# Optimization experiments

Measured on AMD Instinct MI355X. Metric: run time of the kernel, lower is better.

## Reference

```python
"""Hybrid diffusion / flow-matching backbone layer over latent tokens with an un-noised context prefix.

Inputs:
  x      (BATCH, SEQ, D_MODEL)      noisy latent tokens, flattened grid of width GRID_W
  c      (BATCH, D_MODEL)           per-sample conditioning (timestep + pooled condition)
  ctx    (BATCH, CTX_LEN, D_MODEL)  context tokens (no grid, no position)
  c_ctx  (D_MODEL,)                 learned modulation vector used for context tokens
  per-layer weights stacked on a leading DEPTH axis
Output:
  latent stream (BATCH, SEQ, D_MODEL)

Per layer: sandwich-normed, adaLN-modulated parallel token mixers
(windowed GQA with sinks + 2-D axial rotary, 2-D neighbourhood attention with
relative-position bias) merged by per-channel sigmoid gates and one output
projection; then a sandwich-normed, adaLN-modulated gated ConvFFN.
"""
import jax
import jax.numpy as jnp
from jax import lax

D_MODEL = 2048
BATCH = 4
SEQ = 8192
DEPTH = 1

CTX_LEN = 256
GRID_W = 64
HEAD_DIM = D_MODEL // 16
N_HEADS_A = 8
N_KV_A = 2
GQA_GROUP = N_HEADS_A // N_KV_A
WINDOW = 128
BLOCK = 128
N_HEADS_B = 8
NB_ROWS = 8
NB_COLS = 16
D_FF = ((8 * D_MODEL // 3 + 255) // 256) * 256
CONV_W = 3
ROPE_BASE = 10000.0
EPS = 1e-6
NEG_INF = -1e30

W_QA = N_HEADS_A * HEAD_DIM
W_KA = N_KV_A * HEAD_DIM
W_B = N_HEADS_B * HEAD_DIM
SPLIT_WIDTHS = (W_QA, W_KA, W_KA, W_B, W_B, W_B, D_MODEL, D_MODEL)
SPLIT_POINTS = tuple(sum(SPLIT_WIDTHS[:i + 1]) for i in range(len(SPLIT_WIDTHS) - 1))
D_IN = sum(SPLIT_WIDTHS)


def rms_norm(x, g):
    xf = x.astype(jnp.float32)
    y = xf * lax.rsqrt(jnp.mean(jnp.square(xf), axis=-1, keepdims=True) + EPS)
    return (y * g.astype(jnp.float32)).astype(x.dtype)


def modulate(h, shift, scale):
    return h * (1 + scale) + shift


def axial_rope(t, row, col):
    half = t.shape[-1] // 2

    def rot(ta, pos):
        n = ta.shape[-1] // 2
        inv = ROPE_BASE ** (-jnp.arange(n, dtype=jnp.float32) / n)
        ang = pos.astype(jnp.float32)[:, None] * inv[None, :]
        cos = jnp.cos(ang)[None, :, None, :]
        sin = jnp.sin(ang)[None, :, None, :]
        t1 = ta[..., :n].astype(jnp.float32)
        t2 = ta[..., n:].astype(jnp.float32)
        return jnp.concatenate([t1 * cos - t2 * sin, t2 * cos + t1 * sin], axis=-1).astype(ta.dtype)

    return jnp.concatenate([rot(t[..., :half], row), rot(t[..., half:], col)], axis=-1)


def context_attention(qc, kc, vc, sink):
    b, l, kv, g, d = qc.shape
    s = jnp.einsum('bqkgd,bjkd->bkgqj', qc, kc, preferred_element_type=jnp.float32) * (d ** -0.5)
    if sink is not None:
        sink_col = jnp.broadcast_to(sink.astype(jnp.float32)[None, :, :, None, None], s.shape[:-1] + (1,))
        s = jnp.concatenate([s, sink_col], axis=-1)
    p = jax.nn.softmax(s, axis=-1)
    if sink is not None:
        p = p[..., :-1]
    o = jnp.einsum('bkgqj,bjkd->bqkgd', p.astype(vc.dtype), vc)
    return o.reshape(b, l, kv * g * d)


def window_gqa_latent(q, k, v, kc, vc, sink):
    b, s, _, d = q.shape
    nb = s // BLOCK
    scale = d ** -0.5
    qb = q.reshape(b, nb, BLOCK, N_KV_A, GQA_GROUP, d)

    def band(t):
        tp = jnp.pad(t, ((0, 0), (BLOCK, BLOCK), (0, 0), (0, 0))).reshape(b, nb + 2, BLOCK, N_KV_A, d)
        return jnp.concatenate([tp[:, :-2], tp[:, 1:-1], tp[:, 2:]], axis=2)

    kb, vb = band(k), band(v)
    s_loc = jnp.einsum('bnqkgd,bnjkd->bnkgqj', qb, kb, preferred_element_type=jnp.float32) * scale
    blk = jnp.arange(nb)[:, None, None]
    q_pos = blk * BLOCK + jnp.arange(BLOCK)[None, :, None]
    k_pos = (blk - 1) * BLOCK + jnp.arange(3 * BLOCK)[None, None, :]
    valid = (k_pos >= 0) & (k_pos < s) & (jnp.abs(k_pos - q_pos) <= WINDOW)
    s_loc = jnp.where(valid[None, :, None, None], s_loc, NEG_INF)
    s_ctx = jnp.einsum('bnqkgd,bjkd->bnkgqj', qb, kc, preferred_element_type=jnp.float32) * scale
    sink_col = jnp.broadcast_to(
        sink.reshape(N_KV_A, GQA_GROUP).astype(jnp.float32)[None, None, :, :, None, None],
        s_ctx.shape[:-1] + (1,))
    p = jax.nn.softmax(jnp.concatenate([s_loc, s_ctx, sink_col], axis=-1), axis=-1).astype(v.dtype)
    n_loc = 3 * BLOCK
    n_ctx = kc.shape[1]
    o = (jnp.einsum('bnkgqj,bnjkd->bnqkgd', p[..., :n_loc], vb)
         + jnp.einsum('bnkgqj,bjkd->bnqkgd', p[..., n_loc:n_loc + n_ctx], vc))
    return o.reshape(b, s, N_HEADS_A * d)


def neighbourhood_latent(q, k, v, kc, vc, rpb):
    b, s, h, d = q.shape
    rows = s // GRID_W
    kr = min(NB_ROWS, rows)
    scale = d ** -0.5
    r = jnp.arange(rows)
    row_idx = jnp.clip(r - kr // 2, 0, rows - kr)[:, None] + jnp.arange(kr)[None, :]
    cq = jnp.arange(GRID_W)
    col_start = jnp.clip(cq - NB_COLS // 2, 0, GRID_W - NB_COLS)
    col_valid = (cq[None, :] >= col_start[:, None]) & (cq[None, :] < col_start[:, None] + NB_COLS)
    qg = q.reshape(b, rows, GRID_W, h, d)
    kg = k.reshape(b, rows, GRID_W, h, d)[:, row_idx]
    vg = v.reshape(b, rows, GRID_W, h, d)[:, row_idx]
    s_nb = jnp.einsum('brqhd,brikhd->brhqik', qg, kg, preferred_element_type=jnp.float32) * scale
    dr = row_idx - r[:, None] + (NB_ROWS - 1)
    dc = jnp.clip(cq[None, :] - cq[:, None], -(NB_COLS - 1), NB_COLS - 1) + (NB_COLS - 1)
    bias = rpb[:, dr[:, :, None, None], dc[None, None, :, :]]
    bias = jnp.transpose(bias, (1, 0, 3, 2, 4)).astype(jnp.float32)
    s_nb = jnp.where(col_valid[:, None, :], s_nb + bias[None], NEG_INF)
    n_loc = kr * GRID_W
    s_nb = s_nb.reshape(b, rows, h, GRID_W, n_loc)
    s_ctx = jnp.einsum('brqhd,bjhd->brhqj', qg, kc, preferred_element_type=jnp.float32) * scale
    p = jax.nn.softmax(jnp.concatenate([s_nb, s_ctx], axis=-1), axis=-1).astype(v.dtype)
    p_nb = p[..., :n_loc].reshape(b, rows, h, GRID_W, kr, GRID_W)
    o = (jnp.einsum('brhqik,brikhd->brqhd', p_nb, vg)
         + jnp.einsum('brhqj,bjhd->brqhd', p[..., n_loc:], vc))
    return o.reshape(b, s, h * d)


def mixer_sublayer(h, hc, w_in, sink_a, rpb_b, w_br_a, w_br_b, w_o, need_ctx):
    b, s, _ = h.shape
    l = hc.shape[1]
    t = jnp.arange(s)
    row, col = t // GRID_W, t % GRID_W
    qa, ka, va, qb, kb, vb, ga, gb = jnp.split(h @ w_in, SPLIT_POINTS, axis=-1)
    qa_c, ka_c, va_c, qb_c, kb_c, vb_c, ga_c, gb_c = jnp.split(hc @ w_in, SPLIT_POINTS, axis=-1)

    qa = axial_rope(qa.reshape(b, s, N_HEADS_A, HEAD_DIM), row, col)
    ka = axial_rope(ka.reshape(b, s, N_KV_A, HEAD_DIM), row, col)
    va = va.reshape(b, s, N_KV_A, HEAD_DIM)
    ka_c = ka_c.reshape(b, l, N_KV_A, HEAD_DIM)
    va_c = va_c.reshape(b, l, N_KV_A, HEAD_DIM)
    qb = qb.reshape(b, s, N_HEADS_B, HEAD_DIM)
    kb = kb.reshape(b, s, N_HEADS_B, HEAD_DIM)
    vb = vb.reshape(b, s, N_HEADS_B, HEAD_DIM)
    kb_c = kb_c.reshape(b, l, N_HEADS_B, HEAD_DIM)
    vb_c = vb_c.reshape(b, l, N_HEADS_B, HEAD_DIM)

    oa = window_gqa_latent(qa, ka, va, ka_c, va_c, sink_a)
    ob = neighbourhood_latent(qb, kb, vb, kb_c, vb_c, rpb_b)
    y = (jax.nn.sigmoid(ga) * (oa @ w_br_a) + jax.nn.sigmoid(gb) * (ob @ w_br_b)) @ w_o

    yc = None
    if need_ctx:
        oa_c = context_attention(qa_c.reshape(b, l, N_KV_A, GQA_GROUP, HEAD_DIM), ka_c, va_c,
                                 sink_a.reshape(N_KV_A, GQA_GROUP))
        ob_c = context_attention(qb_c.reshape(b, l, N_HEADS_B, 1, HEAD_DIM), kb_c, vb_c, None)
        yc = (jax.nn.sigmoid(ga_c) * (oa_c @ w_br_a) + jax.nn.sigmoid(gb_c) * (ob_c @ w_br_b)) @ w_o
    return y, yc


def depthwise_conv(u, w, bias):
    pad = CONV_W // 2
    t = u.shape[1]
    up = jnp.pad(u, ((0, 0), (pad, pad), (0, 0)))
    out = bias
    for j in range(CONV_W):
        out = out + up[:, j:j + t] * w[j]
    return out


def conv_ffn(h, w_up, conv_w, conv_b, w_down):
    u = depthwise_conv(h @ w_up, conv_w, conv_b)
    a, g = jnp.split(u, 2, axis=-1)
    return (jax.nn.silu(g) * a) @ w_down


def setup_inputs(seed: int = 0) -> dict:
    key = jax.random.key(seed)
    ks = jax.random.split(key, 20)

    def nrm(k, shape, scale):
        return jax.random.normal(k, shape, jnp.float32) * scale

    def gain(k):
        return 1.0 + nrm(k, (DEPTH, D_MODEL), 0.05)

    return {
        'x': nrm(ks[0], (BATCH, SEQ, D_MODEL), 1.0),
        'c': nrm(ks[1], (BATCH, D_MODEL), 1.0),
        'ctx': nrm(ks[2], (BATCH, CTX_LEN, D_MODEL), 1.0),
        'c_ctx': nrm(ks[3], (D_MODEL,), 1.0),
        'w_mod': nrm(ks[4], (DEPTH, D_MODEL, 6 * D_MODEL), D_MODEL ** -0.5),
        'b_mod': nrm(ks[5], (DEPTH, 6 * D_MODEL), 0.01),
        'g_attn_pre': gain(ks[6]),
        'g_attn_post': gain(ks[7]),
        'g_ffn_pre': gain(ks[8]),
        'g_ffn_post': gain(ks[9]),
        'w_in': nrm(ks[10], (DEPTH, D_MODEL, D_IN), D_MODEL ** -0.5),
        'sink_a': nrm(ks[11], (DEPTH, N_HEADS_A), 1.0),
        'rpb_b': nrm(ks[12], (DEPTH, N_HEADS_B, 2 * NB_ROWS - 1, 2 * NB_COLS - 1), 0.5),
        'w_br_a': nrm(ks[13], (DEPTH, W_QA, D_MODEL), W_QA ** -0.5),
        'w_br_b': nrm(ks[14], (DEPTH, W_B, D_MODEL), W_B ** -0.5),
        'w_o': nrm(ks[15], (DEPTH, D_MODEL, D_MODEL), D_MODEL ** -0.5),
        'w_up': nrm(ks[16], (DEPTH, D_MODEL, 2 * D_FF), D_MODEL ** -0.5),
        'conv_w': nrm(ks[17], (DEPTH, CONV_W, 2 * D_FF), CONV_W ** -0.5),
        'conv_b': nrm(ks[18], (DEPTH, 2 * D_FF), 0.01),
        'w_down': nrm(ks[19], (DEPTH, D_FF, D_MODEL), D_FF ** -0.5),
    }


def reference(x, c, ctx, c_ctx, w_mod, b_mod, g_attn_pre, g_attn_post, g_ffn_pre, g_ffn_post,
              w_in, sink_a, rpb_b, w_br_a, w_br_b, w_o, w_up, conv_w, conv_b, w_down):
    for l in range(DEPTH):
        need_ctx = l < DEPTH - 1
        mod = jax.nn.silu(c) @ w_mod[l] + b_mod[l]
        mod_c = jax.nn.silu(c_ctx) @ w_mod[l] + b_mod[l]
        sh1, sc1, gt1, sh2, sc2, gt2 = [m[:, None, :] for m in jnp.split(mod, 6, axis=-1)]
        csh1, csc1, cgt1, csh2, csc2, cgt2 = jnp.split(mod_c, 6, axis=-1)

        h = modulate(rms_norm(x, g_attn_pre[l]), sh1, sc1)
        hc = modulate(rms_norm(ctx, g_attn_pre[l]), csh1, csc1)
        y, yc = mixer_sublayer(h, hc, w_in[l], sink_a[l], rpb_b[l], w_br_a[l], w_br_b[l], w_o[l], need_ctx)
        x = x + gt1 * rms_norm(y, g_attn_post[l])

        h = modulate(rms_norm(x, g_ffn_pre[l]), sh2, sc2)
        x = x + gt2 * rms_norm(conv_ffn(h, w_up[l], conv_w[l], conv_b[l], w_down[l]), g_ffn_post[l])

        if need_ctx:
            ctx = ctx + cgt1 * rms_norm(yc, g_attn_post[l])
            hc = modulate(rms_norm(ctx, g_ffn_pre[l]), csh2, csc2)
            ctx = ctx + cgt2 * rms_norm(conv_ffn(hc, w_up[l], conv_w[l], conv_b[l], w_down[l]), g_ffn_post[l])
    return x
```

## Files before the change

### kernel.hip

```cpp
#include <hip/hip_runtime.h>
#include <hip/hip_cooperative_groups.h>
#include <cstdio>
#include <cstdint>
namespace cg = cooperative_groups;

#ifndef MK_N_LAUNCHES
#define MK_N_LAUNCHES 1
#endif

#define LAS __attribute__((address_space(3)))
typedef unsigned short bf16_t;
typedef short bf16x8 __attribute__((ext_vector_type(8)));
typedef short s16x4 __attribute__((ext_vector_type(4)));
typedef float f32x4 __attribute__((ext_vector_type(4)));
typedef float f32x2 __attribute__((ext_vector_type(2)));
typedef float f32x16 __attribute__((ext_vector_type(16)));
typedef unsigned u32x4 __attribute__((ext_vector_type(4)));
typedef unsigned u32x2 __attribute__((ext_vector_type(2)));

constexpr int DM = 2048, NBATCH = 4, SEQ = 8192, CTXL = 256;
constexpr int MTOK = NBATCH * SEQ;
constexpr int MCTX = NBATCH * CTXL;
constexpr int MALL = MTOK + MCTX;
constexpr int DIN = 8704, DFF = 5632, DUP = 2 * DFF;
constexpr int C_QA = 0, C_KA = 1024, C_VA = 1280, C_QB = 1536, C_KB = 2560, C_VB = 3584, C_GA = 4608, C_GB = 6656;
constexpr int NMOD = 6 * DM;
constexpr float EPS = 1e-6f;
constexpr float LOG2E = 1.4426950408889634f;
constexpr float QSCALE = 0.08838834764831845f * LOG2E;
constexpr float NEGBIG = -1e30f;

constexpr size_t MiB = 1u << 20;
constexpr size_t WS_BAR = 16384, CTL_ZERO_BYTES = 64 * 1024;
constexpr size_t WS_MOD = 64 * 1024;
constexpr size_t WS_ROPEC = 512 * 1024;
constexpr size_t WS_ROPES = 768 * 1024;
constexpr size_t WS_WIN = 4 * MiB;
constexpr size_t WS_WBA = 38 * MiB;
constexpr size_t WS_WBB = 42 * MiB;
constexpr size_t WS_WO = 46 * MiB;
constexpr size_t WS_WUP = 54 * MiB;
constexpr size_t WS_WDN = 98 * MiB;
constexpr size_t WS_H = 120 * MiB;
constexpr size_t WS_OAB = 252 * MiB;
constexpr size_t WS_QKVG = 380 * MiB;
constexpr size_t WS_Y = 380 * MiB;
constexpr size_t WS_ACT = 508 * MiB;
constexpr size_t WS_HALO = 860 * MiB;
constexpr size_t WS_END = 941 * MiB;

constexpr int LDS_BYTES = 147456;

__device__ __forceinline__ unsigned cvt_pk_bf16(float lo, float hi) { unsigned r; asm volatile("v_cvt_pk_bf16_f32 %0, %1, %2" : "=v"(r) : "v"(lo), "v"(hi)); return r; }
__device__ __forceinline__ float bf_lo(unsigned w) { return __uint_as_float(w << 16); }
__device__ __forceinline__ float bf_hi(unsigned w) { return __uint_as_float(w & 0xffff0000u); }
__device__ __forceinline__ float wave_sum(float v) {
#pragma unroll
    for (int o = 1; o < 64; o <<= 1) v += __shfl_xor(v, o);
    return v;
}
__device__ __forceinline__ float sigmoidf_(float x) { return __builtin_amdgcn_rcpf(1.0f + __builtin_amdgcn_exp2f(-x * LOG2E)); }
template <int CTRL> __device__ __forceinline__ float dppf(float old, float src) {
    return __int_as_float(__builtin_amdgcn_update_dpp(__float_as_int(old), __float_as_int(src), CTRL, 0xf, 0xf, false));
}


#define XB_TMO      128
#define XB_XCNT(j)  (256  + 64 * (j))
#define XB_XSUB(j)  (1280 + 64 * (j))
#define XB_XGEN(j)  (2304 + 64 * (j))
#define XB_TOP      3328
#define XB_TOPGEN   3392
#define XCD_BAR_WORDS 3456
#define XB_SPIN_CAP (1u << 18)
__device__ __forceinline__ unsigned xb_ld(unsigned* p)              { return __hip_atomic_load(p, __ATOMIC_RELAXED, __HIP_MEMORY_SCOPE_AGENT); }
__device__ __forceinline__ unsigned xb_add(unsigned* p, unsigned v) { return __hip_atomic_fetch_add(p, v, __ATOMIC_RELAXED, __HIP_MEMORY_SCOPE_AGENT); }
__device__ __forceinline__ unsigned xb_xcc_id() { return (unsigned)__builtin_amdgcn_s_getreg((3 << 11) | 20) & 0xFu; }
#define XB_SPIN(cond, bar) do { unsigned _sp = 0; while (cond) { __builtin_amdgcn_s_sleep(1); \
    if ((++_sp & 255u) == 0u) { if (xb_ld(&(bar)[XB_TMO])) break; if (_sp > XB_SPIN_CAP) { atomicAdd(&(bar)[XB_TMO], 1u); break; } } } } while (0)
struct XcdBarrier { unsigned* bar; unsigned x; volatile LAS unsigned* st; };
__device__ __forceinline__ XcdBarrier xcd_barrier_post(unsigned* bar, volatile LAS unsigned* st) {
    XcdBarrier b; b.bar = bar; b.x = xb_xcc_id(); b.st = st;
    if (threadIdx.x == 0) (void)xb_add(&bar[XB_XCNT(b.x)], 1u);
    return b;
}
__device__ __forceinline__ void xcd_barrier_complete(unsigned* bar, unsigned x, unsigned& nloc, unsigned& nx) {
    const unsigned G = gridDim.x * gridDim.y * gridDim.z;
    unsigned sum, cnt, mine, sp = 0u;
    for (;;) {
        sum = 0u; cnt = 0u; mine = 0u;
#pragma unroll
        for (unsigned j = 0; j < 16; ++j) { const unsigned c = xb_ld(&bar[XB_XCNT(j)]); sum += c; cnt += (c > 0u) ? 1u : 0u; mine = (j == x) ? c : mine; }
        if (sum == G) break;
        __builtin_amdgcn_s_sleep(1);
        if ((++sp & 255u) == 0u) { if (xb_ld(&bar[XB_TMO])) break; if (sp > XB_SPIN_CAP) { atomicAdd(&bar[XB_TMO], 1u); break; } }
    }
    nloc = mine > 0u ? mine : 1u; nx = cnt > 0u ? cnt : 1u;
}
__device__ __forceinline__ void xcd_barrier(const XcdBarrier& b) {
    asm volatile("s_waitcnt vmcnt(0)" ::: "memory");
    __syncthreads();
    if (threadIdx.x == 0) {
        unsigned* bar = b.bar;
        __builtin_amdgcn_s_waitcnt(0);
        unsigned nloc = b.st[0], nx = b.st[1];
        if (nloc == 0u) { xcd_barrier_complete(bar, b.x, nloc, nx); b.st[0] = nloc; b.st[1] = nx; }
        const unsigned old = xb_add(&bar[XB_XSUB(b.x)], 1u);
        const unsigned gen = old / nloc;
        if (old + 1u == (gen + 1u) * nloc) {
            __builtin_amdgcn_fence(__ATOMIC_RELEASE, "agent");
            asm volatile("s_waitcnt vmcnt(0)" ::: "memory");
            const unsigned og = xb_add(&bar[XB_TOP], 1u);
            const unsigned tg = og / nx;
            if (og + 1u == (tg + 1u) * nx) xb_add(&bar[XB_TOPGEN], 1u);
            else XB_SPIN(xb_ld(&bar[XB_TOPGEN]) == tg, bar);
            __builtin_amdgcn_fence(__ATOMIC_ACQUIRE, "agent");
            xb_add(&bar[XB_XGEN(b.x)], 1u);
            asm volatile("s_waitcnt vmcnt(0)" ::: "memory");
        } else {
            XB_SPIN(xb_ld(&bar[XB_XGEN(b.x)]) == gen, bar);
            __builtin_amdgcn_fence(__ATOMIC_ACQUIRE, "agent");
            asm volatile("s_waitcnt vmcnt(0)" ::: "memory");
        }
    }
    __syncthreads();
}

namespace pg8 {
constexpr int BM = 256, BK = 64, HALF = 128, HTB = HALF * BK * 2, STAGE_BYTES = 8 * HTB, NXCD = 8, WGM = 8;
__host__ __device__ __forceinline__ int lds_byte(int r, int c) { const int st = (r >> 4) * 2 + (c >> 5), rr = r & 15, cc = c & 31, ob = rr * 64 + cc * 2; return st * 1024 + (ob ^ (((ob >> 9) & 1) << 5)); }
__host__ __device__ __forceinline__ void stage_rc(int b, int& R, int& C) { const int st = b / 1024, sb = b % 1024, swz = sb ^ (((sb >> 9) & 1) << 5); R = (st >> 1) * 16 + swz / 64; C = (st & 1) * 32 + (swz % 64) / 2; }
__host__ __device__ __forceinline__ int perm32(int rho) { const int n = rho >> 4, i = rho & 15; return 8 * (i >> 2) + 4 * n + (i & 3); }

struct Unit { int pm, pn, seg; };
struct Gemm { const bf16_t* A; const bf16_t* Bt; int lda, ldb, K; const bf16_t* A2; const bf16_t* Bt2; };

struct Order {
    int nM, nN, nwg, G, c, extra, twoseg;
    __device__ void init(int nM_, int nN_, int G_, int c_, int extra_, int twoseg_ = 0) { nM = nM_; nN = nN_; nwg = nM * nN; G = G_; c = c_; extra = extra_; twoseg = twoseg_; }
    __device__ bool next(int i, Unit& u) const {
        u.seg = twoseg ? (i & 1) : 0; if (twoseg) i >>= 1;
        const long L = (long)i * G + c; if (L >= nwg + extra) return false;
        if (L >= nwg) { const int idx = (int)L - nwg, k = idx % 10; u.pm = 128 + idx / 10; u.pn = k < 2 ? 4 + k : 8 + k; return true; }
        int wgid = (int)L; { const int q = nwg / NXCD, r = nwg % NXCD, xcd = wgid % NXCD, off = wgid / NXCD; wgid = (xcd < r ? xcd * (q + 1) : r * (q + 1) + (xcd - r) * q) + off; }
        const int nig = WGM * nN, gid = wgid / nig, fm = gid * WGM, gsz = (nM - fm) < WGM ? (nM - fm) : WGM;
        u.pm = fm + ((wgid % nig) % gsz); u.pn = (wgid % nig) / gsz; return true;
    }
};

typedef f32x4 Acc[2][2][4][2];

struct EpiBf16 {
    static constexpr bool PERM = true;
    __device__ __forceinline__ static bool keep_acc(const Unit&) { return false; }
    bf16_t* O; int ldc;
    __device__ __forceinline__ void operator()(Acc& acc, const Unit& u, int wr, int wc, int fr, int fq) const {
        const int row0 = u.pm * BM + wr * 64 + fr, col0 = u.pn * BM + wc * 32 + 8 * fq;
#pragma unroll
        for (int ai = 0; ai < 2; ++ai)
#pragma unroll
            for (int m = 0; m < 4; ++m) { bf16_t* rowp = O + (size_t)(row0 + ai * HALF + m * 16) * ldc + col0;
#pragma unroll
                for (int bj = 0; bj < 2; ++bj) { const f32x4 v0 = acc[ai][bj][m][0], v1 = acc[ai][bj][m][1];
                    u32x4 w; w.x = cvt_pk_bf16(v0[0], v0[1]); w.y = cvt_pk_bf16(v0[2], v0[3]); w.z = cvt_pk_bf16(v1[0], v1[1]); w.w = cvt_pk_bf16(v1[2], v1[3]);
                    *(u32x4*)(rowp + bj * HALF) = w; } }
    }
};

struct EpiQKV {
    static constexpr bool PERM = true;
    __device__ __forceinline__ static bool keep_acc(const Unit&) { return false; }
    bf16_t* O; const float* rc; const float* rs;
    __device__ __forceinline__ void operator()(Acc& acc, const Unit& u, int wr, int wc, int fr, int fq) const {
        const int pn = u.pn; int mode = 0;
        if (pn <= 4) mode = (u.pm < 128) ? 1 : 0; else if (pn >= 6 && pn <= 9) mode = 2; else if (pn >= 18) mode = 3;
        const float qs = (pn < 4 || mode == 2) ? QSCALE : 1.0f;
        const int row0 = u.pm * BM + wr * 64 + fr, col0 = pn * BM + wc * 32 + 8 * fq;
        const int ridx = 16 * (wc & 1) + 4 * fq;
        f32x4 cq[2][4], sq[2][4];
#pragma unroll
        for (int ai = 0; ai < 2; ++ai)
#pragma unroll
            for (int m = 0; m < 4; ++m) { cq[ai][m] = (f32x4){1.f, 1.f, 1.f, 1.f}; sq[ai][m] = (f32x4){0.f, 0.f, 0.f, 0.f};
                if (mode == 1) { const int t = (row0 + ai * HALF + m * 16) & (SEQ - 1); const int pos = (wc >> 1) ? (t & 63) : (t >> 6); cq[ai][m] = *(const f32x4*)(rc + pos * 32 + ridx); sq[ai][m] = *(const f32x4*)(rs + pos * 32 + ridx); } }
#pragma unroll
        for (int ai = 0; ai < 2; ++ai)
#pragma unroll
            for (int m = 0; m < 4; ++m) { const int row = row0 + ai * HALF + m * 16; bf16_t* rowp = O + (size_t)row * DIN + col0;
                const f32x4 c4 = cq[ai][m], s4 = sq[ai][m];
#pragma unroll
                for (int bj = 0; bj < 2; ++bj) { f32x4 v0 = acc[ai][bj][m][0], v1 = acc[ai][bj][m][1];
                    if (mode == 1) { const f32x4 o0 = v0 * c4 - v1 * s4, o1 = v1 * c4 + v0 * s4; v0 = o0 * qs; v1 = o1 * qs; }
                    else if (mode == 2) { v0 = v0 * qs; v1 = v1 * qs; }
                    else if (mode == 3) {
#pragma unroll
                        for (int e = 0; e < 4; ++e) { v0[e] = sigmoidf_(v0[e]); v1[e] = sigmoidf_(v1[e]); } }
                    u32x4 w; w.x = cvt_pk_bf16(v0[0], v0[1]); w.y = cvt_pk_bf16(v0[2], v0[3]); w.z = cvt_pk_bf16(v1[0], v1[1]); w.w = cvt_pk_bf16(v1[2], v1[3]);
                    *(u32x4*)(rowp + bj * HALF) = w; } }
    }
};

struct EpiBranch2 {
    static constexpr bool PERM = true;
    __device__ __forceinline__ static bool keep_acc(const Unit& u) { return u.seg == 0; }
    bf16_t* Z; const bf16_t* GA; const bf16_t* GB;
    __device__ __forceinline__ void operator()(Acc& acc, const Unit& u, int wr, int wc, int fr, int fq) const {
        const int row0 = u.pm * BM + wr * 64 + fr, col0 = u.pn * BM + wc * 32 + 8 * fq;
        if (u.seg == 0) {
#pragma unroll
            for (int ai = 0; ai < 2; ++ai)
#pragma unroll
                for (int m = 0; m < 4; ++m) { const size_t ro = (size_t)(row0 + ai * HALF + m * 16) * DIN + col0;
#pragma unroll
                    for (int bj = 0; bj < 2; ++bj) { const u32x4 ga = *(const u32x4*)(GA + ro + bj * HALF), gb = *(const u32x4*)(GB + ro + bj * HALF);
                        f32x4 r0, r1;
                        r0[0] = bf_lo(ga.x) * __builtin_amdgcn_rcpf(fmaxf(bf_lo(gb.x), 1e-20f)); r0[1] = bf_hi(ga.x) * __builtin_amdgcn_rcpf(fmaxf(bf_hi(gb.x), 1e-20f));
                        r0[2] = bf_lo(ga.y) * __builtin_amdgcn_rcpf(fmaxf(bf_lo(gb.y), 1e-20f)); r0[3] = bf_hi(ga.y) * __builtin_amdgcn_rcpf(fmaxf(bf_hi(gb.y), 1e-20f));
                        r1[0] = bf_lo(ga.z) * __builtin_amdgcn_rcpf(fmaxf(bf_lo(gb.z), 1e-20f)); r1[1] = bf_hi(ga.z) * __builtin_amdgcn_rcpf(fmaxf(bf_hi(gb.z), 1e-20f));
                        r1[2] = bf_lo(ga.w) * __builtin_amdgcn_rcpf(fmaxf(bf_lo(gb.w), 1e-20f)); r1[3] = bf_hi(ga.w) * __builtin_amdgcn_rcpf(fmaxf(bf_hi(gb.w), 1e-20f));
                        acc[ai][bj][m][0] *= r0; acc[ai][bj][m][1] *= r1; } }
        } else {
            u32x4 gq[2][4][2];
#pragma unroll
            for (int ai = 0; ai < 2; ++ai)
#pragma unroll
                for (int m = 0; m < 4; ++m)
#pragma unroll
                    for (int bj = 0; bj < 2; ++bj) gq[ai][m][bj] = *(const u32x4*)(GB + (size_t)(row0 + ai * HALF + m * 16) * DIN + col0 + bj * HALF);
#pragma unroll
            for (int ai = 0; ai < 2; ++ai)
#pragma unroll
                for (int m = 0; m < 4; ++m) { const int row = row0 + ai * HALF + m * 16; bf16_t* zp = Z + (size_t)row * DM + col0;
#pragma unroll
                    for (int bj = 0; bj < 2; ++bj) { f32x4 v0 = acc[ai][bj][m][0], v1 = acc[ai][bj][m][1];
                        const u32x4 g = gq[ai][m][bj];
                        v0[0] *= fmaxf(bf_lo(g.x), 1e-20f); v0[1] *= fmaxf(bf_hi(g.x), 1e-20f); v0[2] *= fmaxf(bf_lo(g.y), 1e-20f); v0[3] *= fmaxf(bf_hi(g.y), 1e-20f);
                        v1[0] *= fmaxf(bf_lo(g.z), 1e-20f); v1[1] *= fmaxf(bf_hi(g.z), 1e-20f); v1[2] *= fmaxf(bf_lo(g.w), 1e-20f); v1[3] *= fmaxf(bf_hi(g.w), 1e-20f);
                        u32x4 w; w.x = cvt_pk_bf16(v0[0], v0[1]); w.y = cvt_pk_bf16(v0[2], v0[3]); w.z = cvt_pk_bf16(v1[0], v1[1]); w.w = cvt_pk_bf16(v1[2], v1[3]);
                        *(u32x4*)(zp + bj * HALF) = w; } }
        }
    }
};

struct EpiUp {
    static constexpr bool PERM = true;
    __device__ __forceinline__ static bool keep_acc(const Unit&) { return false; }
    bf16_t* ACT; bf16_t* HALO; const float* cw; const float* cb;
    __device__ __forceinline__ void operator()(Acc& acc, const Unit& u, int wr, int wc, int fr, int fq) const {
        const int cc = wc * 32 + 8 * fq, acol = u.pn * HALF + cc;
        f32x4 cwa[2][4], cwg[2][4];
#pragma unroll
        for (int n = 0; n < 2; ++n) { const int ca = acol + 4 * n, cg_ = DFF + acol + 4 * n;
            cwa[n][0] = *(const f32x4*)(cw + ca); cwa[n][1] = *(const f32x4*)(cw + DUP + ca); cwa[n][2] = *(const f32x4*)(cw + 2 * DUP + ca); cwa[n][3] = *(const f32x4*)(cb + ca);
            cwg[n][0] = *(const f32x4*)(cw + cg_); cwg[n][1] = *(const f32x4*)(cw + DUP + cg_); cwg[n][2] = *(const f32x4*)(cw + 2 * DUP + cg_); cwg[n][3] = *(const f32x4*)(cb + cg_); }
#pragma unroll
        for (int ai = 0; ai < 2; ++ai) { const int chunk = u.pm * 4 + ai * 2 + wr;
            if (fr < 2 || fr >= 14) { const int slot = fr < 2 ? fr : fr - 12;
                bf16_t* hp = HALO + ((size_t)(chunk * 4 + slot) * DUP + u.pn * BM + cc);
#pragma unroll
                for (int bj = 0; bj < 2; ++bj) { const f32x4 v0 = fr < 2 ? acc[ai][bj][0][0] : acc[ai][bj][3][0], v1 = fr < 2 ? acc[ai][bj][0][1] : acc[ai][bj][3][1];
                    u32x4 w; w.x = cvt_pk_bf16(v0[0], v0[1]); w.y = cvt_pk_bf16(v0[2], v0[3]); w.z = cvt_pk_bf16(v1[0], v1[1]); w.w = cvt_pk_bf16(v1[2], v1[3]);
                    *(u32x4*)(hp + bj * HALF) = w; } } }
#pragma unroll
        for (int n = 0; n < 2; ++n) {
            const f32x4 wa0 = cwa[n][0], wa1 = cwa[n][1], wa2 = cwa[n][2], ba = cwa[n][3];
            const f32x4 wg0 = cwg[n][0], wg1 = cwg[n][1], wg2 = cwg[n][2], bg = cwg[n][3];
#pragma unroll
            for (int k = 0; k < 4; ++k)
#pragma unroll
                for (int ai = 0; ai < 2; ++ai) {
                    float ra[4], rg[4], pa[4], pg[4], na[4], ng[4];
#pragma unroll
                    for (int m = 0; m < 4; ++m) { ra[m] = acc[ai][0][m][n][k]; rg[m] = acc[ai][1][m][n][k]; }
#pragma unroll
                    for (int m = 0; m < 4; ++m) {
                        const float oa = m > 0 ? dppf<0x121>(ra[m - 1], ra[m - 1]) : 0.f, og = m > 0 ? dppf<0x121>(rg[m - 1], rg[m - 1]) : 0.f;
                        pa[m] = dppf<0x111>(oa, ra[m]); pg[m] = dppf<0x111>(og, rg[m]);
                        const float qa = m < 3 ? dppf<0x12F>(ra[m + 1], ra[m + 1]) : 0.f, qg = m < 3 ? dppf<0x12F>(rg[m + 1], rg[m + 1]) : 0.f;
                        na[m] = dppf<0x101>(qa, ra[m]); ng[m] = dppf<0x101>(qg, rg[m]);
                    }
#pragma unroll
                    for (int m = 0; m < 4; ++m) {
                        const float va = ba[k] + wa0[k] * pa[m] + wa1[k] * ra[m] + wa2[k] * na[m];
                        const float vg = bg[k] + wg0[k] * pg[m] + wg1[k] * rg[m] + wg2[k] * ng[m];
                        acc[ai][0][m][n][k] = va * vg * sigmoidf_(vg);
                    }
                }
        }
        const int row0 = u.pm * BM + wr * 64 + fr;
#pragma unroll
        for (int ai = 0; ai < 2; ++ai)
#pragma unroll
            for (int m = 0; m < 4; ++m) { const f32x4 v0 = acc[ai][0][m][0], v1 = acc[ai][0][m][1];
                u32x4 w; w.x = cvt_pk_bf16(v0[0], v0[1]); w.y = cvt_pk_bf16(v0[2], v0[3]); w.z = cvt_pk_bf16(v1[0], v1[1]); w.w = cvt_pk_bf16(v1[2], v1[3]);
                *(u32x4*)(ACT + (size_t)(row0 + ai * HALF + m * 16) * DFF + acol) = w; }
    }
};

template <class Epi, class Sched, bool ALIGN_EPI, bool SP2>
__device__ __forceinline__ void gemm_phase(LAS unsigned char* lds, const Gemm g, const Sched& S, const Epi& E) {
    int tid = threadIdx.x; asm volatile("" : "+v"(tid));
    const int wid = __builtin_amdgcn_readfirstlane(tid >> 6), lane = tid & 63, wr = wid >> 2, wc = wid & 3, fr = lane & 15, fq = lane >> 4;
    const int K = g.K, nt = K / BK;
    unsigned voffA[2], voffB[2];
#pragma unroll
    for (int i = 0; i < 2; ++i) { int R, C; stage_rc(tid * 16 + i * 8192, R, C); const int Rb = Epi::PERM ? ((R & ~31) + perm32(R & 31)) : R;
        voffA[i] = (unsigned)(R * g.lda + C) * 2u; voffB[i] = (unsigned)(Rb * g.ldb + C) * 2u; }
    const size_t kstep = (size_t)(BK * 2);
    const size_t hA = (size_t)HALF * g.lda * 2, hB = (size_t)HALF * g.ldb * 2;
    const size_t tA = 2 * hA, tB = 2 * hB;
    const unsigned ldsw = (unsigned)wid * 1024u;
    const int aoff = lds_byte(wr * 64 + fr, fq * 8), boff = lds_byte(wc * 32 + fr, fq * 8);
#define PG8_SA(b, h) (((b) * 2 + (h)) * HTB)
#define PG8_SB(b, h) ((4 + (b) * 2 + (h)) * HTB)
#define PG8_STAGE(bufoff, gbase, voff) do { _Pragma("unroll") for (int _i = 0; _i < 2; ++_i) \
        __builtin_amdgcn_global_load_lds((const unsigned*)((const char*)(gbase) + (voff)[_i]), (LAS unsigned*)(lds + (bufoff) + ldsw + _i * 8192), 16, 0, 0); } while (0)
#define PG8_LDA(dst, b, h) do { _Pragma("unroll") for (int m = 0; m < 4; ++m) _Pragma("unroll") for (int k = 0; k < 2; ++k) dst[m][k] = *(const LAS bf16x8*)(lds + PG8_SA(b, h) + aoff + m * 2048 + k * 1024); } while (0)
#define PG8_LDB(dst, b, h) do { _Pragma("unroll") for (int n = 0; n < 2; ++n) _Pragma("unroll") for (int k = 0; k < 2; ++k) dst[n][k] = *(const LAS bf16x8*)(lds + PG8_SB(b, h) + boff + n * 2048 + k * 1024); } while (0)
#define PG8_MMA(ai, bj, At, Bt) do { __builtin_amdgcn_s_setprio(1); _Pragma("unroll") for (int m = 0; m < 4; ++m) _Pragma("unroll") for (int n = 0; n < 2; ++n) _Pragma("unroll") for (int k = 0; k < 2; ++k) \
        acc[ai][bj][m][n] = __builtin_amdgcn_mfma_f32_16x16x32_bf16(Bt[n][k], At[m][k], acc[ai][bj][m][n], 0, 0, 0); __builtin_amdgcn_s_setprio(0); } while (0)
#define PG8_WAIT_V(n) asm volatile("s_waitcnt vmcnt(" #n ")" ::: "memory")
#define PG8_WAIT_L(n) asm volatile("s_waitcnt lgkmcnt(" #n ")" ::: "memory")
#define PG8_BAR __builtin_amdgcn_s_barrier()
#define PG8_SCHED __builtin_amdgcn_sched_barrier(0)
    Unit cur, nxt; int ui = 0;
    if (!S.next(0, cur)) return;
    Acc acc;
#pragma unroll
    for (int a = 0; a < 2; ++a)
#pragma unroll
        for (int b = 0; b < 2; ++b)
#pragma unroll
            for (int m = 0; m < 4; ++m)
#pragma unroll
                for (int n = 0; n < 2; ++n) acc[a][b][m][n] = (f32x4){0.f, 0.f, 0.f, 0.f};
    bf16x8 At[4][2], B0[2][2], B1[2][2];
    const char* cA = (const char*)(cur.seg ? g.A2 : g.A) + (size_t)cur.pm * tA; const char* cB = (const char*)(cur.seg ? g.Bt2 : g.Bt) + (size_t)cur.pn * tB;
    if constexpr (SP2) {
        PG8_STAGE(PG8_SB(0, 0), cB, voffB); PG8_STAGE(PG8_SB(0, 1), cB + hB, voffB); PG8_STAGE(PG8_SA(0, 0), cA, voffA); PG8_STAGE(PG8_SA(0, 1), cA + hA, voffA);
        if (wr == 1) PG8_BAR;
        PG8_WAIT_V(2); PG8_BAR;
        PG8_STAGE(PG8_SB(1, 0), cB + kstep, voffB); PG8_STAGE(PG8_SA(1, 0), cA + kstep, voffA); PG8_STAGE(PG8_SB(1, 1), cB + hB + kstep, voffB);
        PG8_WAIT_V(6); PG8_BAR;
    } else {
        PG8_STAGE(PG8_SB(0, 0), cB, voffB); PG8_STAGE(PG8_SA(0, 0), cA, voffA); PG8_STAGE(PG8_SB(0, 1), cB + hB, voffB); PG8_STAGE(PG8_SA(0, 1), cA + hA, voffA);
        if (wr == 1) PG8_BAR;
        PG8_WAIT_V(4); PG8_BAR;
        PG8_STAGE(PG8_SB(1, 0), cB + kstep, voffB); PG8_STAGE(PG8_SA(1, 0), cA + kstep, voffA); PG8_STAGE(PG8_SB(1, 1), cB + hB + kstep, voffB);
        PG8_WAIT_V(6); PG8_BAR;
    }
    for (;;) {
        const bool has_next = S.next(ui + 1, nxt);
        const char* nA = has_next ? (const char*)(nxt.seg ? g.A2 : g.A) + (size_t)nxt.pm * tA : cA; const char* nB = has_next ? (const char*)(nxt.seg ? g.Bt2 : g.Bt) + (size_t)nxt.pn * tB : cB;
        for (int t = 0; t < nt; t += 2) {
            const bool last = (t == nt - 2);
            const char* a1 = cA + (size_t)(t + 1) * kstep;
            const char* a2 = last ? nA : cA + (size_t)(t + 2) * kstep; const char* b2 = last ? nB : cB + (size_t)(t + 2) * kstep;
            const char* a3 = a2 + kstep; const char* b3 = b2 + kstep;
            if constexpr (SP2) {
            PG8_LDB(B0, 0, 0); PG8_LDB(B1, 0, 1); PG8_SCHED; PG8_LDA(At, 0, 0); PG8_STAGE(PG8_SA(1, 1), a1 + hA, voffA);
            PG8_WAIT_V(8); PG8_WAIT_L(0); PG8_BAR; PG8_MMA(0, 0, At, B0); PG8_MMA(0, 1, At, B1); PG8_BAR; PG8_SCHED;
            PG8_LDA(At, 0, 1); PG8_STAGE(PG8_SB(0, 0), b2, voffB); PG8_STAGE(PG8_SB(0, 1), b2 + hB, voffB); PG8_STAGE(PG8_SA(0, 0), a2, voffA);
            PG8_WAIT_V(8); PG8_WAIT_L(0); PG8_BAR; PG8_MMA(1, 0, At, B0); PG8_MMA(1, 1, At, B1); PG8_BAR; PG8_SCHED;
            PG8_LDB(B0, 1, 0); PG8_LDB(B1, 1, 1); PG8_SCHED; PG8_LDA(At, 1, 0); PG8_STAGE(PG8_SA(0, 1), a2 + hA, voffA);
            PG8_WAIT_V(8); PG8_WAIT_L(0); PG8_BAR; PG8_MMA(0, 0, At, B0); PG8_MMA(0, 1, At, B1); PG8_BAR; PG8_SCHED;
            PG8_LDA(At, 1, 1); PG8_STAGE(PG8_SB(1, 0), b3, voffB); PG8_STAGE(PG8_SB(1, 1), b3 + hB, voffB); PG8_STAGE(PG8_SA(1, 0), a3, voffA);
            PG8_WAIT_V(8); PG8_WAIT_L(0); PG8_BAR; PG8_MMA(1, 0, At, B0); PG8_MMA(1, 1, At, B1); PG8_BAR; PG8_SCHED;
            } else {
            PG8_LDB(B0, 0, 0); PG8_SCHED; PG8_LDA(At, 0, 0); PG8_STAGE(PG8_SA(1, 1), a1 + hA, voffA);
            PG8_WAIT_L(8); PG8_BAR; PG8_WAIT_L(0); PG8_MMA(0, 0, At, B0); PG8_BAR; PG8_SCHED;
            PG8_LDB(B1, 0, 1); PG8_STAGE(PG8_SB(0, 0), b2, voffB);
            PG8_BAR; PG8_WAIT_L(0); PG8_MMA(0, 1, At, B1); PG8_BAR;
            PG8_LDA(At, 0, 1); PG8_STAGE(PG8_SA(0, 0), a2, voffA);
            PG8_BAR; PG8_WAIT_L(0); PG8_MMA(1, 0, At, B0); PG8_BAR; PG8_SCHED;
            PG8_STAGE(PG8_SB(0, 1), b2 + hB, voffB);
            PG8_WAIT_V(6); PG8_BAR; PG8_MMA(1, 1, At, B1); PG8_BAR;
            PG8_LDB(B0, 1, 0); PG8_SCHED; PG8_LDA(At, 1, 0); PG8_STAGE(PG8_SA(0, 1), a2 + hA, voffA);
            PG8_WAIT_L(8); PG8_BAR; PG8_WAIT_L(0); PG8_MMA(0, 0, At, B0); PG8_BAR; PG8_SCHED;
            PG8_LDB(B1, 1, 1); PG8_STAGE(PG8_SB(1, 0), b3, voffB);
            PG8_BAR; PG8_WAIT_L(0); PG8_MMA(0, 1, At, B1); PG8_BAR;
            PG8_LDA(At, 1, 1); PG8_STAGE(PG8_SA(1, 0), a3, voffA);
            PG8_BAR; PG8_WAIT_L(0); PG8_MMA(1, 0, At, B0); PG8_BAR; PG8_SCHED;
            PG8_STAGE(PG8_SB(1, 1), b3 + hB, voffB);
            PG8_WAIT_V(6); PG8_BAR; PG8_MMA(1, 1, At, B1); PG8_BAR;
            }
        }
        if constexpr (ALIGN_EPI) { if (wr == 0) PG8_BAR; }
        E(acc, cur, wr, wc, fr, fq);
        if (!has_next) break;
        if (!Epi::keep_acc(cur))
#pragma unroll
        for (int a = 0; a < 2; ++a)
#pragma unroll
            for (int b = 0; b < 2; ++b)
#pragma unroll
                for (int m = 0; m < 4; ++m)
#pragma unroll
                    for (int n = 0; n < 2; ++n) acc[a][b][m][n] = (f32x4){0.f, 0.f, 0.f, 0.f};
        cur = nxt; cA = nA; cB = nB; ++ui;
        if constexpr (ALIGN_EPI) { if (wr == 1) PG8_BAR; }
    }
    PG8_WAIT_V(0);
    if constexpr (!ALIGN_EPI) { if (wr == 0) PG8_BAR; }
    PG8_BAR;
#undef PG8_SA
#undef PG8_SB
#undef PG8_STAGE
#undef PG8_LDA
#undef PG8_LDB
#undef PG8_MMA
#undef PG8_WAIT_V
#undef PG8_WAIT_L
#undef PG8_BAR
#undef PG8_SCHED
}
}

namespace att {
constexpr int SHM_V = 16384, SHM_K = 16384;
constexpr int OFF_V = 0, OFF_K = 3 * SHM_V, OFF_WS = OFF_K + 3 * SHM_K, OFF_TBL = OFF_WS + 8 * 256 + 1024;
#define KSWZ(row, colB) ((row) * 256 + ((colB) ^ (((row) & 7) << 4)))
#define SBAR() __builtin_amdgcn_sched_barrier(0)
__device__ __forceinline__ int crow(int r, int hi) { return (r & 3) + 8 * (r >> 2) + 4 * hi; }
__device__ __forceinline__ int v_st(int k, int c) { const int kk = (k & ~0xC) | ((k & 4) << 1) | ((k & 8) >> 1); return ((kk >> 3) * 4 + (c >> 5)) * 512 + ((kk & 7) * 32 + (c & 31)) * 2; }
__device__ __forceinline__ int v_rd_base(int lane) { return ((lane & 3) << 3) | (((lane >> 2) & 3) << 6) | (((lane >> 4) & 1) << 5) | (((lane >> 5) & 1) << 8); }
constexpr int v_rd_off(int d0, int ks, int half) { return d0 * 512 + ks * 4096 + half * 2048; }
template <int OFF> __device__ __forceinline__ s16x4 tr_read(int vb) {
    s16x4 r; asm volatile("ds_read_b64_tr_b16 %0, %1 offset:%2" : "=&v"(r) : "v"(vb), "i"(OFF) : "memory"); return r;
}
#define PK(L, H) (bf16x8){L[0], L[1], L[2], L[3], H[0], H[1], H[2], H[3]}
struct VFrag { s16x4 l0, h0, l1, h1, l2, h2, l3, h3; };
template <int D0> __device__ __forceinline__ void pv_reads(VFrag& f, int vb) {
    f.l0 = tr_read<v_rd_off(D0, 0, 0)>(vb); f.h0 = tr_read<v_rd_off(D0, 0, 1)>(vb); f.l1 = tr_read<v_rd_off(D0, 1, 0)>(vb); f.h1 = tr_read<v_rd_off(D0, 1, 1)>(vb);
    f.l2 = tr_read<v_rd_off(D0, 2, 0)>(vb); f.h2 = tr_read<v_rd_off(D0, 2, 1)>(vb); f.l3 = tr_read<v_rd_off(D0, 3, 0)>(vb); f.h3 = tr_read<v_rd_off(D0, 3, 1)>(vb);
}
__device__ __forceinline__ void pv_mma(f32x16& od, const VFrag& f, bf16x8 pa0, bf16x8 pa1, bf16x8 pa2, bf16x8 pa3) {
    od = __builtin_amdgcn_mfma_f32_32x32x16_bf16(pa0, PK(f.l0, f.h0), od, 0, 0, 0);
    od = __builtin_amdgcn_mfma_f32_32x32x16_bf16(pa1, PK(f.l1, f.h1), od, 0, 0, 0);
    od = __builtin_amdgcn_mfma_f32_32x32x16_bf16(pa2, PK(f.l2, f.h2), od, 0, 0, 0);
    od = __builtin_amdgcn_mfma_f32_32x32x16_bf16(pa3, PK(f.l3, f.h3), od, 0, 0, 0);
}
__device__ __forceinline__ void pv_all(f32x16 (&o)[4], int vb, bf16x8 pa0, bf16x8 pa1, bf16x8 pa2, bf16x8 pa3) {
    VFrag fa, fb;
    pv_reads<0>(fa, vb); pv_reads<1>(fb, vb);
    asm volatile("s_waitcnt lgkmcnt(8)" ::: "memory"); SBAR(); pv_mma(o[0], fa, pa0, pa1, pa2, pa3); SBAR();
    pv_reads<2>(fa, vb);
    asm volatile("s_waitcnt lgkmcnt(8)" ::: "memory"); SBAR(); pv_mma(o[1], fb, pa0, pa1, pa2, pa3); SBAR();
    pv_reads<3>(fb, vb);
    asm volatile("s_waitcnt lgkmcnt(8)" ::: "memory"); SBAR(); pv_mma(o[2], fa, pa0, pa1, pa2, pa3); SBAR();
    asm volatile("s_waitcnt lgkmcnt(0)" ::: "memory"); SBAR(); pv_mma(o[3], fb, pa0, pa1, pa2, pa3);
}
#undef PK
template <bool ISB>
__device__ __forceinline__ void attn_unit(LAS unsigned char* lds, const bf16_t* __restrict__ QKVG, bf16_t* __restrict__ OAB, const float* __restrict__ sink, const float* __restrict__ rpb,
                                          int b, int hh, int blk) {
    int tid = threadIdx.x; asm volatile("" : "+v"(tid));
    const int wid = __builtin_amdgcn_readfirstlane(tid >> 6), lane = tid & 63, r32 = lane & 31, hi = lane >> 5;
    LAS unsigned char* V_lds = lds + OFF_V; LAS unsigned char* K_lds = lds + OFF_K;
    LAS float* wsc = (LAS float*)(lds + OFF_WS) + wid * 64;
    LAS float* tbl = (LAS float*)(lds + OFF_TBL);
    int qrow0, qcol, kcol, vcol, ocol, nt, lat0;
    int qoff = (wid & 1) * 32 + r32;
    int rq = 0, wlo = 0;
    if (ISB) {
        const int r0 = blk * 4; rq = r0 + (wid >> 1); wlo = min(max(rq - 4, 0), 120);
        const int kr0 = min(max(r0 - 4, 0), 120), kr1 = min(max(r0 + 3 - 4, 0), 120) + 8;
        lat0 = kr0; nt = 4 + (kr1 - kr0);
        qrow0 = b * SEQ + rq * 64 + (wid & 1) * 32; qcol = C_QB + hh * 128; kcol = C_KB + hh * 128; vcol = C_VB + hh * 128; ocol = 1024 + hh * 128;
    } else {
        const int t0 = blk * 64; const int jl0 = t0 >= 128 ? 0 : (128 - t0) / 64; const int jl1 = min(5, (SEQ + 128 - t0) / 64);
        lat0 = jl0; nt = 4 + (jl1 - jl0);
        const int head = hh * 4 + (wid >> 1);
        qrow0 = b * SEQ + t0 + (wid & 1) * 32; qcol = C_QA + head * 128; kcol = C_KA + hh * 128; vcol = C_VA + hh * 128; ocol = head * 128;
    }
    auto tile_row = [&](int i) -> int {
        if (i < 4) return MTOK + b * CTXL + 64 * i;
        if (ISB) return b * SEQ + (lat0 + i - 4) * 64;
        return b * SEQ + blk * 64 - 128 + 64 * (lat0 + i - 4);
    };
    bf16x8 qr[8];
    { const bf16_t* Qw = QKVG + (size_t)(qrow0 + r32) * DIN + qcol + hi * 8;
#pragma unroll
      for (int d0 = 0; d0 < 8; ++d0) qr[d0] = *(const bf16x8*)(Qw + d0 * 16); }
    float m_reg, l_reg;
    if (ISB) { m_reg = NEGBIG; l_reg = 0.f; for (int i = tid; i < 465; i += 512) tbl[i] = rpb[hh * 465 + i] * LOG2E; }
    else { m_reg = sink[hh * 4 + (wid >> 1)] * LOG2E; l_reg = 1.f; }
    f32x16 o[4];
#pragma unroll
    for (int d = 0; d < 4; ++d)
#pragma unroll
        for (int r = 0; r < 16; ++r) o[d][r] = 0.f;
    const int vb0 = (int)(uintptr_t)V_lds + v_rd_base(lane);
    unsigned koff[2], voff[2];
#pragma unroll
    for (int i = 0; i < 2; ++i) { const int g = (i * 8 + wid) * 64 + lane;
        { const int row = g >> 4, c = (g & 15) ^ (row & 7); koff[i] = (unsigned)(row * DIN + c * 8) * 2u; }
        { const int sub = g >> 5, kk = (sub >> 2) * 8 + ((g >> 2) & 7), c = (sub & 3) * 32 + (g & 3) * 8, k = (kk & ~0xC) | ((kk & 4) << 1) | ((kk & 8) >> 1); voff[i] = (unsigned)(k * DIN + c) * 2u; } }
    const unsigned ldsw = (unsigned)wid * 1024u;
    const int kb0 = r32 * 256 + (((0 + hi) ^ (r32 & 7)) << 4), kb1 = r32 * 256 + (((2 + hi) ^ (r32 & 7)) << 4), kb2 = r32 * 256 + (((4 + hi) ^ (r32 & 7)) << 4), kb3 = r32 * 256 + (((6 + hi) ^ (r32 & 7)) << 4);
#define SSTAGE(R0, bb) do { const char* gk_ = (const char*)(QKVG + (size_t)(R0) * DIN + kcol); const char* gv_ = (const char*)(QKVG + (size_t)(R0) * DIN + vcol); \
        _Pragma("unroll") for (int _i = 0; _i < 2; ++_i) { \
            __builtin_amdgcn_global_load_lds((const unsigned*)(gk_ + koff[_i]), (LAS unsigned*)(K_lds + (bb) * SHM_K + ldsw + _i * 8192), 16, 0, 0); \
            __builtin_amdgcn_global_load_lds((const unsigned*)(gv_ + voff[_i]), (LAS unsigned*)(V_lds + (bb) * SHM_V + ldsw + _i * 8192), 16, 0, 0); } } while (0)
#define PK4(P, BASE, OUT) do { unsigned a0 = cvt_pk_bf16(P[BASE + 0], P[BASE + 1]), a1 = cvt_pk_bf16(P[BASE + 2], P[BASE + 3]);   \
    unsigned b0 = cvt_pk_bf16(P[BASE + 4], P[BASE + 5]), b1 = cvt_pk_bf16(P[BASE + 6], P[BASE + 7]);                              \
    auto r0 = __builtin_amdgcn_permlane32_swap(a0, b0, false, false); auto r1 = __builtin_amdgcn_permlane32_swap(a1, b1, false, false); \
    u32x4 w = {r0[0], r1[0], r0[1], r1[1]}; OUT = *reinterpret_cast<bf16x8*>(&w); } while (0)
#define ATT_FINISH(VS) do { \
        float pmax = p0[0]; \
        _Pragma("unroll") for (int r = 1; r < 16; ++r) pmax = fmaxf(pmax, p0[r]); \
        _Pragma("unroll") for (int r = 0; r < 16; ++r) pmax = fmaxf(pmax, p1[r]); \
        { auto rr = __builtin_amdgcn_permlane32_swap(__float_as_uint(pmax), __float_as_uint(pmax), false, false); \
          pmax = fmaxf(__uint_as_float(rr[0]), __uint_as_float(rr[1])); } \
        if (!__all(pmax - m_reg <= 8.0f)) { \
            const float mn = fmaxf(m_reg, pmax); const float alpha = __builtin_amdgcn_exp2f(m_reg - mn); m_reg = mn; l_reg *= alpha; \
            if (hi == 0) wsc[r32] = alpha; asm volatile("s_waitcnt lgkmcnt(0)" ::: "memory"); \
            _Pragma("unroll") for (int r = 0; r < 16; ++r) { const float al = wsc[crow(r, hi)]; \
                _Pragma("unroll") for (int d = 0; d < 4; ++d) o[d][r] *= al; } \
            asm volatile("s_waitcnt lgkmcnt(0)" ::: "memory"); } \
        float ps = 0.f; \
        _Pragma("unroll") for (int r = 0; r < 16; ++r) { p0[r] = __builtin_amdgcn_exp2f(p0[r] - m_reg); ps += p0[r]; } \
        _Pragma("unroll") for (int r = 0; r < 16; ++r) { p1[r] = __builtin_amdgcn_exp2f(p1[r] - m_reg); ps += p1[r]; } \
        { auto rr = __builtin_amdgcn_permlane32_swap(__float_as_uint(ps), __float_as_uint(ps), false, false); \
          ps = __uint_as_float(rr[0]) + __uint_as_float(rr[1]); } \
        l_reg += ps; \
        bf16x8 pa0, pa1, pa2, pa3; \
        PK4(p0, 0, pa0); PK4(p0, 8, pa1); PK4(p1, 0, pa2); PK4(p1, 8, pa3); \
        pv_all(o, vb0 + (VS) * SHM_V, pa0, pa1, pa2, pa3); } while (0)
    SSTAGE(tile_row(0), 0); asm volatile("s_waitcnt vmcnt(0) lgkmcnt(0)" ::: "memory"); __builtin_amdgcn_s_barrier(); asm volatile("" ::: "memory");
    const bool late = wid >= 4; bool pending = false; int bprev = 0;
    f32x16 p0, p1;
#pragma unroll
    for (int r = 0; r < 16; ++r) { p0[r] = 0.f; p1[r] = 0.f; }
    int bb = 0, bn = 1;
    for (int i = 0; i < nt; ++i) {
        if (i + 1 < nt) SSTAGE(tile_row(i + 1), bn);
        if (late && pending) { ATT_FINISH(bprev); pending = false; }
        bool active = true; int dr = 0, mmode = 0;
        if (ISB) { if (i >= 4) { const int kr = lat0 + i - 4; active = (kr >= wlo) && (kr < wlo + 8); dr = kr - rq + 7; } }
        else { if (i >= 4) { const int jl = lat0 + i - 4; mmode = jl == 0 ? 1 : (jl == 4 ? 2 : 0); } }
        if (active) {
#pragma unroll
            for (int r = 0; r < 16; ++r) { p0[r] = 0.f; p1[r] = 0.f; }
            const LAS unsigned char* Ks = K_lds + bb * SHM_K;
#define KADDR(d0) (Ks + (((d0) & 3) == 0 ? kb0 : ((d0) & 3) == 1 ? kb1 : ((d0) & 3) == 2 ? kb2 : kb3) + ((d0) >> 2) * 128)
#define LOADG(F, g) do { F[0] = *(const LAS bf16x8*)(KADDR(2 * (g))); F[1] = *(const LAS bf16x8*)(KADDR(2 * (g)) + 8192); F[2] = *(const LAS bf16x8*)(KADDR(2 * (g) + 1)); F[3] = *(const LAS bf16x8*)(KADDR(2 * (g) + 1) + 8192); } while (0)
#define MMAG(F, g) do { p0 = __builtin_amdgcn_mfma_f32_32x32x16_bf16(F[0], qr[2 * (g)], p0, 0, 0, 0); p1 = __builtin_amdgcn_mfma_f32_32x32x16_bf16(F[1], qr[2 * (g)], p1, 0, 0, 0); \
                p0 = __builtin_amdgcn_mfma_f32_32x32x16_bf16(F[2], qr[2 * (g) + 1], p0, 0, 0, 0); p1 = __builtin_amdgcn_mfma_f32_32x32x16_bf16(F[3], qr[2 * (g) + 1], p1, 0, 0, 0); } while (0)
            { bf16x8 fa[4], fb[4];
              LOADG(fa, 0); LOADG(fb, 1); SBAR();
              MMAG(fa, 0); SBAR(); LOADG(fa, 2); SBAR();
              MMAG(fb, 1); SBAR(); LOADG(fb, 3); SBAR();
              MMAG(fa, 2); SBAR();
              MMAG(fb, 3); SBAR(); }
#undef KADDR
#undef LOADG
#undef MMAG
            int hi4 = 4 * hi; asm volatile("" : "+v"(hi4));
            if (ISB) {
                if (i >= 4) { int qo_ = qoff; asm volatile("" : "+v"(qo_)); const int cs = min(max(qo_ - 8, 0), 48); const LAS float* tb = tbl + dr * 31 + 15 - qo_;
#pragma unroll
                    for (int r = 0; r < 16; ++r) { const int c0 = crow(r, 0) + hi4, c1 = 32 + c0;
                        const float b0 = tb[c0], b1 = tb[c1];
                        p0[r] = ((unsigned)(c0 - cs) < 16u) ? p0[r] + b0 : NEGBIG;
                        p1[r] = ((unsigned)(c1 - cs) < 16u) ? p1[r] + b1 : NEGBIG; } }
            } else {
                int qo_ = qoff; asm volatile("" : "+v"(qo_));
                if (mmode == 1) {
#pragma unroll
                    for (int r = 0; r < 16; ++r) { const int c0 = crow(r, 0) + hi4, c1 = 32 + c0; p0[r] = c0 >= qo_ ? p0[r] : NEGBIG; p1[r] = c1 >= qo_ ? p1[r] : NEGBIG; } }
                else if (mmode == 2) {
#pragma unroll
                    for (int r = 0; r < 16; ++r) { const int c0 = crow(r, 0) + hi4, c1 = 32 + c0; p0[r] = c0 <= qo_ ? p0[r] : NEGBIG; p1[r] = c1 <= qo_ ? p1[r] : NEGBIG; } }
            }
            if (!late) { ATT_FINISH(bb); } else { pending = true; bprev = bb; }
        }
        asm volatile("s_waitcnt vmcnt(0) lgkmcnt(0)" ::: "memory");
        __builtin_amdgcn_s_barrier(); asm volatile("" ::: "memory");
        bb = bb == 2 ? 0 : bb + 1; bn = bn == 2 ? 0 : bn + 1;
    }
    if (late && pending) { ATT_FINISH(bprev); }
#undef ATT_FINISH
#undef PK4
#undef SSTAGE
    if (hi == 0) wsc[r32] = l_reg; asm volatile("s_waitcnt lgkmcnt(0)" ::: "memory");
    bf16_t* Ow = OAB + (size_t)qrow0 * DM + ocol;
#pragma unroll
    for (int r = 0; r < 16; ++r) { const int orow = crow(r, hi); const float rl = __builtin_amdgcn_rcpf(wsc[orow]);
#pragma unroll
        for (int d0 = 0; d0 < 4; ++d0) { const unsigned w = cvt_pk_bf16(o[d0][r] * rl, 0.f); Ow[(size_t)orow * DM + d0 * 32 + r32] = (bf16_t)(w & 0xffffu); } }
    asm volatile("s_waitcnt lgkmcnt(0)" ::: "memory");
    __syncthreads();
}
}

template <int MODE> __device__ __forceinline__ int dest_row(int o) {
    if (MODE == 1) { if (o >= C_VA) return o; const int base = o & ~63, w = o & 63; return base + (w < 32 ? 8 * (w >> 2) + (w & 3) : 8 * ((w - 32) >> 2) + 4 + (w & 3)); }
    if (MODE == 2) { if (o < DFF) return 256 * (o >> 7) + (o & 127); const int q = o - DFF; return 256 * (q >> 7) + 128 + (q & 127); }
    return o;
}
template <int MODE> __device__ __forceinline__ void p0_transpose_item(const float* __restrict__ W, int K, int N, bf16_t* __restrict__ WT, LAS float* scr, int item, int lane) {
    const int nblk = N / 32, kb = item / nblk, nb = item % nblk, k0 = 64 * kb, n0 = 32 * nb;
    float tv[32];
#pragma unroll
    for (int i = 0; i < 32; ++i) { const int kk = 2 * i + (lane >> 5); tv[i] = __builtin_nontemporal_load(W + (size_t)(k0 + kk) * N + n0 + (lane & 31)); }
#pragma unroll
    for (int i = 0; i < 32; ++i) { const int kk = 2 * i + (lane >> 5); scr[kk * 33 + (lane & 31)] = tv[i]; }
    asm volatile("s_waitcnt lgkmcnt(0)" ::: "memory");
    const int c = lane & 7;
#pragma unroll
    for (int j = 0; j < 4; ++j) { const int n = (lane >> 3) + 8 * j; const LAS float* s = scr + (8 * c) * 33 + n;
        u32x4 o; o.x = cvt_pk_bf16(s[0 * 33], s[1 * 33]); o.y = cvt_pk_bf16(s[2 * 33], s[3 * 33]); o.z = cvt_pk_bf16(s[4 * 33], s[5 * 33]); o.w = cvt_pk_bf16(s[6 * 33], s[7 * 33]);
        *(u32x4*)(WT + (size_t)dest_row<MODE>(n0 + n) * K + k0 + 8 * c) = o; }
    asm volatile("s_waitcnt lgkmcnt(0)" ::: "memory");
}

struct Args { const float* in[20]; float* out; unsigned char* ws; int ph_lo, ph_hi; };
enum { I_X = 0, I_C, I_CTX, I_CCTX, I_WMOD, I_BMOD, I_GAPRE, I_GAPOST, I_GFPRE, I_GFPOST, I_WIN, I_SINK, I_RPB, I_WBA, I_WBB, I_WO, I_WUP, I_CONVW, I_CONVB, I_WDN };
constexpr int NPHASE = 11;

__global__ void __launch_bounds__(512, 2) fwd_mega(Args args) {
    extern __shared__ __attribute__((aligned(16))) unsigned char lds_raw[];
    LAS unsigned char* lds = (LAS unsigned char*)lds_raw;
    cg::grid_group grid = cg::this_grid();
    const int tid = threadIdx.x, lane = tid & 63, wave = __builtin_amdgcn_readfirstlane(tid >> 6);
    const int G = gridDim.x, bid = blockIdx.x;
    const int gw = bid * 8 + wave, NGW = G * 8;
    unsigned char* ws = args.ws;
    float* MOD = (float*)(ws + WS_MOD); float* ROPEC = (float*)(ws + WS_ROPEC); float* ROPES = (float*)(ws + WS_ROPES);
    bf16_t* WIN = (bf16_t*)(ws + WS_WIN); bf16_t* WBA = (bf16_t*)(ws + WS_WBA); bf16_t* WBB = (bf16_t*)(ws + WS_WBB); bf16_t* WO = (bf16_t*)(ws + WS_WO);
    bf16_t* WUP = (bf16_t*)(ws + WS_WUP); bf16_t* WDN = (bf16_t*)(ws + WS_WDN);
    bf16_t* H = (bf16_t*)(ws + WS_H); bf16_t* Z = H; bf16_t* F = H;
    bf16_t* OAB = (bf16_t*)(ws + WS_OAB); bf16_t* H2 = OAB;
    bf16_t* QKVG = (bf16_t*)(ws + WS_QKVG); bf16_t* Y = (bf16_t*)(ws + WS_Y); bf16_t* ACT = (bf16_t*)(ws + WS_ACT); bf16_t* HALO = (bf16_t*)(ws + WS_HALO);
    const int lo = args.ph_lo, hi_ph = args.ph_hi;
    volatile LAS unsigned* MISC = (volatile LAS unsigned*)(lds + 131072 + 320);
    if (tid < 32) MISC[tid] = 0u;
    __syncthreads();
    XcdBarrier xbar = xcd_barrier_post((unsigned*)(ws + WS_BAR), MISC + 8);
#ifndef REPMASK
#define REPMASK 0
#endif
#define NREP(k) ((((REPMASK) >> (k)) & 1) ? 2 : 1)
#define IN(k) (lo <= (k) && (k) < hi_ph)
#define SEAM(k) do { if (IN(k) && IN((k) + 1)) xcd_barrier(xbar); } while (0)
    if (args.ph_lo > NPHASE) grid.sync();

    for (int rep_ = 0; rep_ < NREP(0); ++rep_) if (IN(0)) {
        int tid = threadIdx.x; asm volatile("" : "+v"(tid)); const int lane = tid & 63; (void)lane;
        LAS float* sl = (LAS float*)lds;
        LAS float* red = sl + 5 * DM;
        const float* c = args.in[I_C]; const float* cctx = args.in[I_CCTX];
        for (int i = tid; i < 5 * DM; i += 512) { const int b = i / DM, k = i % DM; const float v = b < 4 ? c[b * DM + k] : cctx[k]; sl[i] = v / (1.0f + __expf(-v)); }
        __syncthreads();
        const float* wmod = args.in[I_WMOD]; const float* bmod = args.in[I_BMOD];
        for (int item = bid; item < NMOD / 32; item += G) {
            const int n0 = item * 32, cn = tid & 31, kg = tid >> 5;
            float a0 = 0.f, a1 = 0.f, a2 = 0.f, a3 = 0.f, a4 = 0.f;
            const float* wp = wmod + (size_t)(kg * 128) * NMOD + n0 + cn; const LAS float* sp = sl + kg * 128;
#pragma unroll 32
            for (int kk = 0; kk < 128; ++kk) { const float w = __builtin_nontemporal_load(wp + (size_t)kk * NMOD);
                a0 += sp[kk] * w; a1 += sp[DM + kk] * w; a2 += sp[2 * DM + kk] * w; a3 += sp[3 * DM + kk] * w; a4 += sp[4 * DM + kk] * w; }
            LAS float* rp = red + (kg * 32 + cn) * 5; rp[0] = a0; rp[1] = a1; rp[2] = a2; rp[3] = a3; rp[4] = a4;
            __syncthreads();
            if (tid < 160) { const int b = tid >> 5, cn2 = tid & 31; float s = 0.f;
#pragma unroll
                for (int q = 0; q < 16; ++q) s += red[(q * 32 + cn2) * 5 + b];
                MOD[b * NMOD + n0 + cn2] = s + bmod[n0 + cn2]; }
            __syncthreads();
        }
        for (int i = bid * 512 + tid; i < 128 * 32; i += G * 512) { const int pos = i >> 5, j = i & 31;
            const float inv = powf(10000.0f, -(float)j / 32.0f); const float ang = (float)pos * inv; ROPEC[i] = cosf(ang); ROPES[i] = sinf(ang); }
        __syncthreads();
        LAS float* scr = (LAS float*)(lds + wave * 16384);
        constexpr int I_IN = (DM / 64) * (DIN / 32), I_BR = (1024 / 64) * (DM / 32), I_O = (DM / 64) * (DM / 32), I_UP = (DM / 64) * (DUP / 32), I_DN = (DFF / 64) * (DM / 32);
        constexpr int NITEMS = I_IN + 2 * I_BR + I_O + I_UP + I_DN;
        for (int it = gw; it < NITEMS; it += NGW) {
            int r = it;
            if (r < I_IN) { p0_transpose_item<1>(args.in[I_WIN], DM, DIN, WIN, scr, r, lane); continue; } r -= I_IN;
            if (r < I_BR) { p0_transpose_item<0>(args.in[I_WBA], 1024, DM, WBA, scr, r, lane); continue; } r -= I_BR;
            if (r < I_BR) { p0_transpose_item<0>(args.in[I_WBB], 1024, DM, WBB, scr, r, lane); continue; } r -= I_BR;
            if (r < I_O) { p0_transpose_item<0>(args.in[I_WO], DM, DM, WO, scr, r, lane); continue; } r -= I_O;
            if (r < I_UP) { p0_transpose_item<2>(args.in[I_WUP], DM, DUP, WUP, scr, r, lane); continue; } r -= I_UP;
            p0_transpose_item<0>(args.in[I_WDN], DFF, DM, WDN, scr, r, lane);
        }
        __syncthreads();
    }
    SEAM(0);

    for (int rep_ = 0; rep_ < NREP(1); ++rep_) if (IN(1)) {
        int tid = threadIdx.x; asm volatile("" : "+v"(tid)); const int lane = tid & 63; (void)lane;
        const float* x = args.in[I_X]; const float* ctx = args.in[I_CTX]; const float* g = args.in[I_GAPRE];
#define P1_LOAD(V, R) do { const f32x4* xr_ = (const f32x4*)(srcb + (size_t)(R) * DM) + lane; \
        _Pragma("unroll") for (int j = 0; j < 8; ++j) V[j] = __builtin_nontemporal_load(xr_ + 64 * j); } while (0)
#define P1_PROC(V, R) do { float ss_ = 0.f; \
        _Pragma("unroll") for (int j = 0; j < 8; ++j) ss_ += (V[j].x * V[j].x + V[j].y * V[j].y) + (V[j].z * V[j].z + V[j].w * V[j].w); \
        const float rstd_ = 1.0f / sqrtf(wave_sum(ss_) * (1.0f / DM) + EPS); u32x2* hr_ = (u32x2*)(H + (row0 + (size_t)(R)) * DM) + lane; \
        _Pragma("unroll") for (int j = 0; j < 8; ++j) { const f32x4 hv = (V[j] * rstd_) * PA[j] + PB[j]; \
            u32x2 w; w.x = cvt_pk_bf16(hv.x, hv.y); w.y = cvt_pk_bf16(hv.z, hv.w); hr_[64 * j] = w; } } while (0)
        for (int b = 0; b < 5; ++b) {
            const int nrows = b < 4 ? SEQ : MCTX; const size_t row0 = b < 4 ? (size_t)b * SEQ : (size_t)MTOK;
            const float* srcb = b < 4 ? x + (size_t)b * SEQ * DM : ctx; const float* mb = MOD + b * NMOD;
            f32x4 PA[8], PB[8];
#pragma unroll
            for (int j = 0; j < 8; ++j) { const int col = 4 * (lane + 64 * j); PA[j] = *(const f32x4*)(g + col) * (*(const f32x4*)(mb + DM + col) + 1.0f); PB[j] = *(const f32x4*)(mb + col); }
            f32x4 va[8], vb[8]; int r = gw;
            if (r < nrows) P1_LOAD(va, r);
            for (; r < nrows; r += 2 * NGW) {
                const int r2 = r + NGW, r3 = r2 + NGW;
                if (r2 < nrows) P1_LOAD(vb, r2);
                P1_PROC(va, r);
                if (r3 < nrows) P1_LOAD(va, r3);
                if (r2 < nrows) P1_PROC(vb, r2);
            }
        }
#undef P1_LOAD
#undef P1_PROC
    }
    SEAM(1);

    for (int rep_ = 0; rep_ < NREP(2); ++rep_) if (IN(2)) {
        pg8::Gemm g{H, WIN, DM, DM, DM, H, WIN}; pg8::Order S; S.init(MTOK / 256, DIN / 256, G, bid, 40);
        pg8::EpiQKV E{QKVG, ROPEC, ROPES};
        pg8::gemm_phase<pg8::EpiQKV, pg8::Order, true, true>(lds, g, S, E);
    }
    SEAM(2);

    for (int rep_ = 0; rep_ < NREP(3); ++rep_) if (IN(3)) {
        const float* sink = args.in[I_SINK]; const float* rpb = args.in[I_RPB];
#ifndef ATT_REP
#define ATT_REP 1
#endif
        const int vcu = (G % 8 == 0) ? (bid & 7) * (G >> 3) + (bid >> 3) : bid;
        for (int i0 = 0; i0 * G + vcu < 2048 * ATT_REP; ++i0) { const int i = i0 & 7;
            const int idx = (i >> 1) * G + vcu;
            if (idx >= 1024) continue;
            if (i & 1) { const int b = idx >> 8, h = (idx >> 5) & 7, rb = idx & 31; att::attn_unit<true>(lds, QKVG, OAB, sink, rpb, b, h, rb); }
            else { const int b = idx >> 8, kvh = (idx >> 7) & 1, blk = idx & 127; att::attn_unit<false>(lds, QKVG, OAB, sink, rpb, b, kvh, blk); }
        }
    }
    SEAM(3);

    for (int rep_ = 0; rep_ < NREP(4); ++rep_) if (IN(4)) {
        pg8::Gemm g{OAB, WBA, DM, 1024, 1024, OAB + 1024, WBB}; pg8::Order S; S.init(MTOK / 256, DM / 256, G, bid, 0, 1);
        pg8::EpiBranch2 E{Z, QKVG + C_GA, QKVG + C_GB};
        pg8::gemm_phase<pg8::EpiBranch2, pg8::Order, true, true>(lds, g, S, E);
    }
    SEAM(4);

    for (int rep_ = 0; rep_ < NREP(5); ++rep_) if (IN(5)) {
        pg8::Gemm g{Z, WO, DM, DM, DM, Z, WO}; pg8::Order S; S.init(MTOK / 256, DM / 256, G, bid, 0);
        pg8::EpiBf16 E{Y, DM};
        pg8::gemm_phase<pg8::EpiBf16, pg8::Order, true, true>(lds, g, S, E);
    }
    SEAM(5);

    for (int rep_ = 0; rep_ < NREP(6); ++rep_) if (IN(6)) {
        int tid = threadIdx.x; asm volatile("" : "+v"(tid)); const int lane = tid & 63; (void)lane;
        const float* x = args.in[I_X]; const float* gpost = args.in[I_GAPOST]; const float* gpre = args.in[I_GFPRE];
#define P6_LOAD(VX, VY, M) do { const f32x4* xr_ = (const f32x4*)(x + (size_t)(M) * DM) + lane; const u32x2* yr_ = (const u32x2*)(Y + (size_t)(M) * DM) + lane; \
        _Pragma("unroll") for (int j = 0; j < 8; ++j) VY[j] = yr_[64 * j]; \
        _Pragma("unroll") for (int j = 0; j < 8; ++j) VX[j] = __builtin_nontemporal_load(xr_ + 64 * j); } while (0)
#define P6_PROC(VX, VY, M) do { float ss_ = 0.f; \
        _Pragma("unroll") for (int j = 0; j < 8; ++j) { const float y0 = bf_lo(VY[j].x), y1 = bf_hi(VY[j].x), y2 = bf_lo(VY[j].y), y3 = bf_hi(VY[j].y); ss_ += (y0 * y0 + y1 * y1) + (y2 * y2 + y3 * y3); } \
        const float rstd_ = 1.0f / sqrtf(wave_sum(ss_) * (1.0f / DM) + EPS); float s2_ = 0.f; \
        _Pragma("unroll") for (int j = 0; j < 8; ++j) { \
            const f32x4 yv = {bf_lo(VY[j].x), bf_hi(VY[j].x), bf_lo(VY[j].y), bf_hi(VY[j].y)}; \
            VX[j] = VX[j] + A1[j] * (yv * rstd_); \
            s2_ += (VX[j].x * VX[j].x + VX[j].y * VX[j].y) + (VX[j].z * VX[j].z + VX[j].w * VX[j].w); } \
        const float rstd2_ = 1.0f / sqrtf(wave_sum(s2_) * (1.0f / DM) + EPS); u32x2* hr_ = (u32x2*)(H2 + (size_t)(M) * DM) + lane; \
        _Pragma("unroll") for (int j = 0; j < 8; ++j) { const f32x4 hv = (VX[j] * rstd2_) * A2[j] + B2[j]; \
            u32x2 w; w.x = cvt_pk_bf16(hv.x, hv.y); w.y = cvt_pk_bf16(hv.z, hv.w); hr_[64 * j] = w; } } while (0)
        for (int b = 0; b < NBATCH; ++b) {
            const float* mb = MOD + b * NMOD; const int mend = (b + 1) * SEQ;
            f32x4 A1[8], A2[8], B2[8];
#pragma unroll
            for (int j = 0; j < 8; ++j) { const int col = 4 * (lane + 64 * j);
                A1[j] = *(const f32x4*)(mb + 2 * DM + col) * *(const f32x4*)(gpost + col);
                A2[j] = *(const f32x4*)(gpre + col) * (*(const f32x4*)(mb + 4 * DM + col) + 1.0f); B2[j] = *(const f32x4*)(mb + 3 * DM + col); }
            f32x4 xa[8]; u32x2 ya[8];
            for (int m = b * SEQ + gw; m < mend; m += NGW) { P6_LOAD(xa, ya, m); P6_PROC(xa, ya, m); }
        }
#undef P6_LOAD
#undef P6_PROC
    }
    SEAM(6);

    for (int rep_ = 0; rep_ < NREP(7); ++rep_) if (IN(7)) {
        pg8::Gemm g{H2, WUP, DM, DM, DM, H2, WUP}; pg8::Order S; S.init(MTOK / 256, DUP / 256, G, bid, 0);
        pg8::EpiUp E{ACT, HALO, args.in[I_CONVW], args.in[I_CONVB]};
        pg8::gemm_phase<pg8::EpiUp, pg8::Order, true, true>(lds, g, S, E);
    }
    SEAM(7);

    for (int rep_ = 0; rep_ < NREP(8); ++rep_) if (IN(8)) {
        int tid = threadIdx.x; asm volatile("" : "+v"(tid)); const int lane = tid & 63; (void)lane;
        const float* cw = args.in[I_CONVW]; const float* cb = args.in[I_CONVB];
        constexpr int NC8 = DFF / 8;
        const int total = 512 * 2 * NC8;
        for (int it = bid * 512 + tid; it < total; it += G * 512) {
            const int cg8 = it % NC8, rs = it / NC8, side = rs & 1, k = rs >> 1;
            const int c0 = cg8 * 8, dcol = 256 * (c0 >> 7) + (c0 & 127);
            const bf16_t* hk = HALO + (size_t)k * 4 * DUP;
            u32x4 ma, mg, za, zg, pa, pg; const u32x4 zero = {0u, 0u, 0u, 0u};
            if (side == 0) {
                if ((k & 127) == 0) { ma = zero; mg = zero; } else { const bf16_t* hm = hk - 4 * DUP + 3 * DUP; ma = *(const u32x4*)(hm + dcol); mg = *(const u32x4*)(hm + dcol + 128); }
                za = *(const u32x4*)(hk + dcol); zg = *(const u32x4*)(hk + dcol + 128);
                pa = *(const u32x4*)(hk + DUP + dcol); pg = *(const u32x4*)(hk + DUP + dcol + 128);
            } else {
                ma = *(const u32x4*)(hk + 2 * DUP + dcol); mg = *(const u32x4*)(hk + 2 * DUP + dcol + 128);
                za = *(const u32x4*)(hk + 3 * DUP + dcol); zg = *(const u32x4*)(hk + 3 * DUP + dcol + 128);
                if ((k & 127) == 127) { pa = zero; pg = zero; } else { const bf16_t* hn = hk + 4 * DUP; pa = *(const u32x4*)(hn + dcol); pg = *(const u32x4*)(hn + dcol + 128); }
            }
            float res[8];
#pragma unroll
            for (int e = 0; e < 8; ++e) {
                const unsigned wm_a = ma[e >> 1], wz_a = za[e >> 1], wp_a = pa[e >> 1], wm_g = mg[e >> 1], wz_g = zg[e >> 1], wp_g = pg[e >> 1];
                const float am = (e & 1) ? bf_hi(wm_a) : bf_lo(wm_a), az = (e & 1) ? bf_hi(wz_a) : bf_lo(wz_a), ap = (e & 1) ? bf_hi(wp_a) : bf_lo(wp_a);
                const float gm = (e & 1) ? bf_hi(wm_g) : bf_lo(wm_g), gz = (e & 1) ? bf_hi(wz_g) : bf_lo(wz_g), gp = (e & 1) ? bf_hi(wp_g) : bf_lo(wp_g);
                const int ca = c0 + e, cgc = DFF + c0 + e;
                const float va = cb[ca] + cw[ca] * am + cw[DUP + ca] * az + cw[2 * DUP + ca] * ap;
                const float vg = cb[cgc] + cw[cgc] * gm + cw[DUP + cgc] * gz + cw[2 * DUP + cgc] * gp;
                res[e] = va * vg * sigmoidf_(vg);
            }
            u32x4 w; w.x = cvt_pk_bf16(res[0], res[1]); w.y = cvt_pk_bf16(res[2], res[3]); w.z = cvt_pk_bf16(res[4], res[5]); w.w = cvt_pk_bf16(res[6], res[7]);
            const int row = k * 64 + (side ? 63 : 0);
            *(u32x4*)(ACT + (size_t)row * DFF + c0) = w;
        }
    }
    SEAM(8);

    for (int rep_ = 0; rep_ < NREP(9); ++rep_) if (IN(9)) {
        pg8::Gemm g{ACT, WDN, DFF, DFF, DFF, ACT, WDN}; pg8::Order S; S.init(MTOK / 256, DM / 256, G, bid, 0);
        pg8::EpiBf16 E{F, DM};
        pg8::gemm_phase<pg8::EpiBf16, pg8::Order, true, true>(lds, g, S, E);
    }
    SEAM(9);

    for (int rep_ = 0; rep_ < NREP(10); ++rep_) if (IN(10)) {
        int tid = threadIdx.x; asm volatile("" : "+v"(tid)); const int lane = tid & 63; (void)lane;
        const float* gpost = args.in[I_GFPOST]; const float* gpost1 = args.in[I_GAPOST]; const float* x = args.in[I_X];
#define PA_LOAD(VX, VY, VF, M) do { const f32x4* xr_ = (const f32x4*)(x + (size_t)(M) * DM) + lane; const u32x2* yr_ = (const u32x2*)(Y + (size_t)(M) * DM) + lane; const u32x2* fr_ = (const u32x2*)(F + (size_t)(M) * DM) + lane; \
        _Pragma("unroll") for (int j = 0; j < 8; ++j) VY[j] = yr_[64 * j]; \
        _Pragma("unroll") for (int j = 0; j < 8; ++j) VF[j] = fr_[64 * j]; \
        _Pragma("unroll") for (int j = 0; j < 8; ++j) VX[j] = __builtin_nontemporal_load(xr_ + 64 * j); } while (0)
#define PA_PROC(VX, VY, VF, M) do { float ss_ = 0.f, sy_ = 0.f; \
        _Pragma("unroll") for (int j = 0; j < 8; ++j) { const float y0 = bf_lo(VY[j].x), y1 = bf_hi(VY[j].x), y2 = bf_lo(VY[j].y), y3 = bf_hi(VY[j].y); sy_ += (y0 * y0 + y1 * y1) + (y2 * y2 + y3 * y3); } \
        _Pragma("unroll") for (int j = 0; j < 8; ++j) { const float y0 = bf_lo(VF[j].x), y1 = bf_hi(VF[j].x), y2 = bf_lo(VF[j].y), y3 = bf_hi(VF[j].y); ss_ += (y0 * y0 + y1 * y1) + (y2 * y2 + y3 * y3); } \
        const float rstdy_ = 1.0f / sqrtf(wave_sum(sy_) * (1.0f / DM) + EPS); \
        const float rstd_ = 1.0f / sqrtf(wave_sum(ss_) * (1.0f / DM) + EPS); \
        f32x4* orow_ = (f32x4*)(args.out + (size_t)(M) * DM) + lane; \
        _Pragma("unroll") for (int j = 0; j < 8; ++j) { \
            const f32x4 yv = {bf_lo(VY[j].x), bf_hi(VY[j].x), bf_lo(VY[j].y), bf_hi(VY[j].y)}; \
            const f32x4 fv = {bf_lo(VF[j].x), bf_hi(VF[j].x), bf_lo(VF[j].y), bf_hi(VF[j].y)}; \
            const f32x4 x1 = VX[j] + A1[j] * (yv * rstdy_); \
            __builtin_nontemporal_store(x1 + A3[j] * (fv * rstd_), orow_ + 64 * j); } } while (0)
        for (int b = 0; b < NBATCH; ++b) {
            const float* mb = MOD + b * NMOD; const int mend = (b + 1) * SEQ;
            f32x4 A1[8], A3[8];
#pragma unroll
            for (int j = 0; j < 8; ++j) { const int col = 4 * (lane + 64 * j);
                A1[j] = *(const f32x4*)(mb + 2 * DM + col) * *(const f32x4*)(gpost1 + col);
                A3[j] = *(const f32x4*)(mb + 5 * DM + col) * *(const f32x4*)(gpost + col); }
            f32x4 xa[8]; u32x2 ya[8], fa[8];
            for (int m = b * SEQ + gw; m < mend; m += NGW) { PA_LOAD(xa, ya, fa, m); PA_PROC(xa, ya, fa, m); }
        }
#undef PA_LOAD
#undef PA_PROC
    }
#undef IN
#undef SEAM
}

extern "C" void kernel_launch(void* const* d_in, const int* in_sizes, int n_in, void* d_out, int out_size, void* d_ws, size_t ws_size, hipStream_t stream) {
    static int grid = 0;
    if (grid == 0) {
        if (n_in != 20 || in_sizes[0] != MTOK * DM || out_size != MTOK * DM || ws_size < WS_END) {
            fprintf(stderr, "kernel_launch: unexpected shapes: n_in %d in0 %d out %d ws %zu (need >= %zu)\n", n_in, n_in > 0 ? in_sizes[0] : -1, out_size, ws_size, (size_t)WS_END); grid = -1; return; }
        int dev = 0, cus = 0, per_cu = 0;
        if (hipGetDevice(&dev) != hipSuccess || hipDeviceGetAttribute(&cus, hipDeviceAttributeMultiprocessorCount, dev) != hipSuccess) { fprintf(stderr, "kernel_launch: device query failed\n"); grid = -1; return; }
        if (hipFuncSetAttribute((const void*)fwd_mega, hipFuncAttributeMaxDynamicSharedMemorySize, LDS_BYTES) != hipSuccess) { fprintf(stderr, "kernel_launch: hipFuncSetAttribute failed\n"); grid = -1; return; }
        if (hipOccupancyMaxActiveBlocksPerMultiprocessor(&per_cu, (const void*)fwd_mega, 512, LDS_BYTES) != hipSuccess || per_cu < 1) { fprintf(stderr, "kernel_launch: occupancy query says %d\n", per_cu); per_cu = 1; }
        (void)hipGetLastError();
        grid = cus * 1;
        if (grid != 256) fprintf(stderr, "kernel_launch: note: %d CUs\n", cus);
    }
    if (grid < 0) return;
    if (hipMemsetAsync(d_ws, 0, CTL_ZERO_BYTES, stream) != hipSuccess) { fprintf(stderr, "kernel_launch: memset failed\n"); return; }
    Args a{};
    for (int i = 0; i < 20; ++i) a.in[i] = (const float*)d_in[i];
    a.out = (float*)d_out; a.ws = (unsigned char*)d_ws;
#if MK_N_LAUNCHES == 1
    a.ph_lo = 0; a.ph_hi = NPHASE;
    void* kargs[] = {&a};
    hipError_t e = hipLaunchCooperativeKernel((const void*)fwd_mega, dim3(grid), dim3(512), kargs, LDS_BYTES, stream);
    if (e != hipSuccess) fprintf(stderr, "kernel_launch: cooperative launch failed: %s (grid %d)\n", hipGetErrorString(e), grid);
#else
    for (int p = 0; p < NPHASE; ++p) { a.ph_lo = p; a.ph_hi = p + 1;
        hipLaunchKernelGGL(fwd_mega, dim3(grid), dim3(512), LDS_BYTES, stream, a);
        const hipError_t le = hipPeekAtLastError(); if (le != hipSuccess) { fprintf(stderr, "kernel_launch: launch %d failed: %s\n", p, hipGetErrorName(le)); break; } }
#endif
}
```

Baseline: 4.301 ms.

## Quantize FFN up-projection GEMM to int8 with per-row and per-column scales

Converts the ConvFFN up-projection GEMM from bf16 MFMA to int8 MFMA (16x16x64 i8). Activations are quantized per token with an absmax scale in the pre-FFN norm phase, and weights are quantized per output column in phase 0/1 using a column-max pass with atomics. The epilogue dequantizes the int32 accumulators with the row and column scales before the conv/SwiGLU. This halves operand bandwidth and doubles MFMA throughput for the largest GEMM, at the cost of int8 quantization error and extra weight-quantization work inside the timed kernel.

```diff
diff --git a/kernel.hip b/kernel.hip
--- a/kernel.hip
+++ b/kernel.hip
@@ -17,6 +17,7 @@
 typedef float f32x16 __attribute__((ext_vector_type(16)));
 typedef unsigned u32x4 __attribute__((ext_vector_type(4)));
 typedef unsigned u32x2 __attribute__((ext_vector_type(2)));
+typedef int i32x4 __attribute__((ext_vector_type(4)));
 
 constexpr int DM = 2048, NBATCH = 4, SEQ = 8192, CTXL = 256;
 constexpr int MTOK = NBATCH * SEQ;
@@ -35,6 +36,9 @@
 constexpr size_t WS_MOD = 64 * 1024;
 constexpr size_t WS_ROPEC = 512 * 1024;
 constexpr size_t WS_ROPES = 768 * 1024;
+constexpr size_t WS_SA = 1 * MiB;
+constexpr size_t WS_SB = 1 * MiB + 256 * 1024;
+constexpr size_t WS_CM = 1 * MiB + 512 * 1024;
 constexpr size_t WS_WIN = 4 * MiB;
 constexpr size_t WS_WBA = 38 * MiB;
 constexpr size_t WS_WBB = 42 * MiB;
@@ -58,6 +62,15 @@
 #pragma unroll
     for (int o = 1; o < 64; o <<= 1) v += __shfl_xor(v, o);
     return v;
+}
+__device__ __forceinline__ float wave_max(float v) {
+#pragma unroll
+    for (int o = 1; o < 64; o <<= 1) v = fmaxf(v, __shfl_xor(v, o));
+    return v;
+}
+__device__ __forceinline__ unsigned pack_i8x4(float a, float b, float c, float d) {
+    const int ia = __float2int_rn(a), ib = __float2int_rn(b), ic = __float2int_rn(c), id = __float2int_rn(d);
+    return (unsigned)(ia & 0xff) | ((unsigned)(ib & 0xff) << 8) | ((unsigned)(ic & 0xff) << 16) | ((unsigned)(id & 0xff) << 24);
 }
 __device__ __forceinline__ float sigmoidf_(float x) { return __builtin_amdgcn_rcpf(1.0f + __builtin_amdgcn_exp2f(-x * LOG2E)); }
 template <int CTRL> __device__ __forceinline__ float dppf(float old, float src) {
@@ -151,7 +164,7 @@
 typedef f32x4 Acc[2][2][4][2];
 
 struct EpiBf16 {
-    static constexpr bool PERM = true;
+    static constexpr bool PERM = true, I8 = false; typedef f32x4 AccT;
     __device__ __forceinline__ static bool keep_acc(const Unit&) { return false; }
     bf16_t* O; int ldc;
     __device__ __forceinline__ void operator()(Acc& acc, const Unit& u, int wr, int wc, int fr, int fq) const {
@@ -168,7 +181,7 @@
 };
 
 struct EpiQKV {
-    static constexpr bool PERM = true;
+    static constexpr bool PERM = true, I8 = false; typedef f32x4 AccT;
     __device__ __forceinline__ static bool keep_acc(const Unit&) { return false; }
     bf16_t* O; const float* rc; const float* rs;
     __device__ __forceinline__ void operator()(Acc& acc, const Unit& u, int wr, int wc, int fr, int fq) const {
@@ -201,7 +214,7 @@
 };
 
 struct EpiBranch2 {
-    static constexpr bool PERM = true;
+    static constexpr bool PERM = true, I8 = false; typedef f32x4 AccT;
     __device__ __forceinline__ static bool keep_acc(const Unit& u) { return u.seg == 0; }
     bf16_t* Z; const bf16_t* GA; const bf16_t* GB;
     __device__ __forceinline__ void operator()(Acc& acc, const Unit& u, int wr, int wc, int fr, int fq) const {
@@ -243,16 +256,33 @@
 };
 
 struct EpiUp {
-    static constexpr bool PERM = true;
+    static constexpr bool PERM = true, I8 = true; typedef f32x4 AccT;
     __device__ __forceinline__ static bool keep_acc(const Unit&) { return false; }
-    bf16_t* ACT; bf16_t* HALO; const float* cw; const float* cb;
+    bf16_t* ACT; bf16_t* HALO; const float* cw; const float* cb; const float* SA; const float* SB;
     __device__ __forceinline__ void operator()(Acc& acc, const Unit& u, int wr, int wc, int fr, int fq) const {
-        const int cc = wc * 32 + 8 * fq, acol = u.pn * HALF + cc;
-        f32x4 cwa[2][4], cwg[2][4];
-#pragma unroll
-        for (int n = 0; n < 2; ++n) { const int ca = acol + 4 * n, cg_ = DFF + acol + 4 * n;
-            cwa[n][0] = *(const f32x4*)(cw + ca); cwa[n][1] = *(const f32x4*)(cw + DUP + ca); cwa[n][2] = *(const f32x4*)(cw + 2 * DUP + ca); cwa[n][3] = *(const f32x4*)(cb + ca);
-            cwg[n][0] = *(const f32x4*)(cw + cg_); cwg[n][1] = *(const f32x4*)(cw + DUP + cg_); cwg[n][2] = *(const f32x4*)(cw + 2 * DUP + cg_); cwg[n][3] = *(const f32x4*)(cb + cg_); }
+        int cc = wc * 32 + 8 * fq; asm volatile("" : "+v"(cc));
+        const int acol = u.pn * HALF + cc;
+        {
+          f32x4 sb[2][2];
+#pragma unroll
+          for (int bj = 0; bj < 2; ++bj)
+#pragma unroll
+              for (int n = 0; n < 2; ++n) sb[bj][n] = *(const f32x4*)(SB + u.pn * BM + bj * HALF + cc + 4 * n);
+#pragma unroll
+          for (int ai = 0; ai < 2; ++ai)
+#pragma unroll
+              for (int m = 0; m < 4; ++m) { const float sa = SA[u.pm * BM + ai * HALF + wr * 64 + m * 16 + fr];
+#pragma unroll
+                  for (int bj = 0; bj < 2; ++bj)
+#pragma unroll
+                      for (int n = 0; n < 2; ++n) { const f32x4 q = acc[ai][bj][m][n]; f32x4 v;
+#pragma unroll
+                          for (int e = 0; e < 4; ++e) v[e] = (float)__float_as_int(q[e]) * (sa * sb[bj][n][e]);
+                          acc[ai][bj][m][n] = v; } } }
+        f32x4 cwa[4], cwg[4];
+        { const int ca = acol, cg_ = DFF + acol;
+            cwa[0] = *(const f32x4*)(cw + ca); cwa[1] = *(const f32x4*)(cw + DUP + ca); cwa[2] = *(const f32x4*)(cw + 2 * DUP + ca); cwa[3] = *(const f32x4*)(cb + ca);
+            cwg[0] = *(const f32x4*)(cw + cg_); cwg[1] = *(const f32x4*)(cw + DUP + cg_); cwg[2] = *(const f32x4*)(cw + 2 * DUP + cg_); cwg[3] = *(const f32x4*)(cb + cg_); }
 #pragma unroll
         for (int ai = 0; ai < 2; ++ai) { const int chunk = u.pm * 4 + ai * 2 + wr;
             if (fr < 2 || fr >= 14) { const int slot = fr < 2 ? fr : fr - 12;
@@ -263,28 +293,33 @@
                     *(u32x4*)(hp + bj * HALF) = w; } } }
 #pragma unroll
         for (int n = 0; n < 2; ++n) {
-            const f32x4 wa0 = cwa[n][0], wa1 = cwa[n][1], wa2 = cwa[n][2], ba = cwa[n][3];
-            const f32x4 wg0 = cwg[n][0], wg1 = cwg[n][1], wg2 = cwg[n][2], bg = cwg[n][3];
+            if (n == 1) { const int ca = acol + 4, cg_ = DFF + acol + 4;
+                cwa[0] = *(const f32x4*)(cw + ca); cwa[1] = *(const f32x4*)(cw + DUP + ca); cwa[2] = *(const f32x4*)(cw + 2 * DUP + ca); cwa[3] = *(const f32x4*)(cb + ca);
+                cwg[0] = *(const f32x4*)(cw + cg_); cwg[1] = *(const f32x4*)(cw + DUP + cg_); cwg[2] = *(const f32x4*)(cw + 2 * DUP + cg_); cwg[3] = *(const f32x4*)(cb + cg_); }
+            const f32x4 wa0 = cwa[0], wa1 = cwa[1], wa2 = cwa[2], ba = cwa[3];
+            const f32x4 wg0 = cwg[0], wg1 = cwg[1], wg2 = cwg[2], bg = cwg[3];
 #pragma unroll
             for (int k = 0; k < 4; ++k)
 #pragma unroll
                 for (int ai = 0; ai < 2; ++ai) {
-                    float ra[4], rg[4], pa[4], pg[4], na[4], ng[4];
-#pragma unroll
-                    for (int m = 0; m < 4; ++m) { ra[m] = acc[ai][0][m][n][k]; rg[m] = acc[ai][1][m][n][k]; }
-#pragma unroll
-                    for (int m = 0; m < 4; ++m) {
-                        const float oa = m > 0 ? dppf<0x121>(ra[m - 1], ra[m - 1]) : 0.f, og = m > 0 ? dppf<0x121>(rg[m - 1], rg[m - 1]) : 0.f;
-                        pa[m] = dppf<0x111>(oa, ra[m]); pg[m] = dppf<0x111>(og, rg[m]);
-                        const float qa = m < 3 ? dppf<0x12F>(ra[m + 1], ra[m + 1]) : 0.f, qg = m < 3 ? dppf<0x12F>(rg[m + 1], rg[m + 1]) : 0.f;
-                        na[m] = dppf<0x101>(qa, ra[m]); ng[m] = dppf<0x101>(qg, rg[m]);
-                    }
-#pragma unroll
-                    for (int m = 0; m < 4; ++m) {
-                        const float va = ba[k] + wa0[k] * pa[m] + wa1[k] * ra[m] + wa2[k] * na[m];
-                        const float vg = bg[k] + wg0[k] * pg[m] + wg1[k] * rg[m] + wg2[k] * ng[m];
-                        acc[ai][0][m][n][k] = va * vg * sigmoidf_(vg);
-                    }
+                    float va[4];
+                    { float ra[4];
+#pragma unroll
+                      for (int m = 0; m < 4; ++m) ra[m] = acc[ai][0][m][n][k];
+#pragma unroll
+                      for (int m = 0; m < 4; ++m) {
+                          const float oa = m > 0 ? dppf<0x121>(ra[m - 1], ra[m - 1]) : 0.f; const float pa = dppf<0x111>(oa, ra[m]);
+                          const float qa = m < 3 ? dppf<0x12F>(ra[m + 1], ra[m + 1]) : 0.f; const float na = dppf<0x101>(qa, ra[m]);
+                          va[m] = ba[k] + wa0[k] * pa + wa1[k] * ra[m] + wa2[k] * na; } }
+                    { float rg[4];
+#pragma unroll
+                      for (int m = 0; m < 4; ++m) rg[m] = acc[ai][1][m][n][k];
+#pragma unroll
+                      for (int m = 0; m < 4; ++m) {
+                          const float og = m > 0 ? dppf<0x121>(rg[m - 1], rg[m - 1]) : 0.f; const float pg = dppf<0x111>(og, rg[m]);
+                          const float qg = m < 3 ? dppf<0x12F>(rg[m + 1], rg[m + 1]) : 0.f; const float ng = dppf<0x101>(qg, rg[m]);
+                          const float vg = bg[k] + wg0[k] * pg + wg1[k] * rg[m] + wg2[k] * ng;
+                          acc[ai][0][m][n][k] = va[m] * vg * sigmoidf_(vg); } }
                 }
         }
         const int row0 = u.pm * BM + wr * 64 + fr;
@@ -297,6 +332,13 @@
     }
 };
 
+__device__ __forceinline__ f32x4 mma_one(bf16x8 a, bf16x8 b, f32x4 c) { return __builtin_amdgcn_mfma_f32_16x16x32_bf16(a, b, c, 0, 0, 0); }
+__device__ __forceinline__ i32x4 mma_one(bf16x8 a, bf16x8 b, i32x4 c) { return __builtin_amdgcn_mfma_i32_16x16x64_i8(__builtin_bit_cast(i32x4, a), __builtin_bit_cast(i32x4, b), c, 0, 0, 0); }
+
+template <bool I8> __device__ __forceinline__ f32x4 mma_sel(bf16x8 a, bf16x8 b, f32x4 c) {
+    if constexpr (I8) return __builtin_bit_cast(f32x4, __builtin_amdgcn_mfma_i32_16x16x64_i8(__builtin_bit_cast(i32x4, a), __builtin_bit_cast(i32x4, b), __builtin_bit_cast(i32x4, c), 0, 0, 0));
+    else return __builtin_amdgcn_mfma_f32_16x16x32_bf16(a, b, c, 0, 0, 0);
+}
 template <class Epi, class Sched, bool ALIGN_EPI, bool SP2>
 __device__ __forceinline__ void gemm_phase(LAS unsigned char* lds, const Gemm g, const Sched& S, const Epi& E) {
     int tid = threadIdx.x; asm volatile("" : "+v"(tid));
@@ -318,14 +360,14 @@
 #define PG8_LDA(dst, b, h) do { _Pragma("unroll") for (int m = 0; m < 4; ++m) _Pragma("unroll") for (int k = 0; k < 2; ++k) dst[m][k] = *(const LAS bf16x8*)(lds + PG8_SA(b, h) + aoff + m * 2048 + k * 1024); } while (0)
 #define PG8_LDB(dst, b, h) do { _Pragma("unroll") for (int n = 0; n < 2; ++n) _Pragma("unroll") for (int k = 0; k < 2; ++k) dst[n][k] = *(const LAS bf16x8*)(lds + PG8_SB(b, h) + boff + n * 2048 + k * 1024); } while (0)
 #define PG8_MMA(ai, bj, At, Bt) do { __builtin_amdgcn_s_setprio(1); _Pragma("unroll") for (int m = 0; m < 4; ++m) _Pragma("unroll") for (int n = 0; n < 2; ++n) _Pragma("unroll") for (int k = 0; k < 2; ++k) \
-        acc[ai][bj][m][n] = __builtin_amdgcn_mfma_f32_16x16x32_bf16(Bt[n][k], At[m][k], acc[ai][bj][m][n], 0, 0, 0); __builtin_amdgcn_s_setprio(0); } while (0)
+        acc[ai][bj][m][n] = mma_sel<Epi::I8>(Bt[n][k], At[m][k], acc[ai][bj][m][n]); __builtin_amdgcn_s_setprio(0); } while (0)
 #define PG8_WAIT_V(n) asm volatile("s_waitcnt vmcnt(" #n ")" ::: "memory")
 #define PG8_WAIT_L(n) asm volatile("s_waitcnt lgkmcnt(" #n ")" ::: "memory")
 #define PG8_BAR __builtin_amdgcn_s_barrier()
 #define PG8_SCHED __builtin_amdgcn_sched_barrier(0)
     Unit cur, nxt; int ui = 0;
     if (!S.next(0, cur)) return;
-    Acc acc;
+    typedef typename Epi::AccT AccT; AccT acc[2][2][4][2];
 #pragma unroll
     for (int a = 0; a < 2; ++a)
 #pragma unroll
@@ -333,7 +375,7 @@
 #pragma unroll
             for (int m = 0; m < 4; ++m)
 #pragma unroll
-                for (int n = 0; n < 2; ++n) acc[a][b][m][n] = (f32x4){0.f, 0.f, 0.f, 0.f};
+                for (int n = 0; n < 2; ++n) acc[a][b][m][n] = AccT{};
     bf16x8 At[4][2], B0[2][2], B1[2][2];
     const char* cA = (const char*)(cur.seg ? g.A2 : g.A) + (size_t)cur.pm * tA; const char* cB = (const char*)(cur.seg ? g.Bt2 : g.Bt) + (size_t)cur.pn * tB;
     if constexpr (SP2) {
@@ -396,7 +438,7 @@
 #pragma unroll
                 for (int m = 0; m < 4; ++m)
 #pragma unroll
-                    for (int n = 0; n < 2; ++n) acc[a][b][m][n] = (f32x4){0.f, 0.f, 0.f, 0.f};
+                    for (int n = 0; n < 2; ++n) acc[a][b][m][n] = AccT{};
         cur = nxt; cA = nA; cB = nB; ++ui;
         if constexpr (ALIGN_EPI) { if (wr == 1) PG8_BAR; }
     }
@@ -630,6 +672,7 @@
     float* MOD = (float*)(ws + WS_MOD); float* ROPEC = (float*)(ws + WS_ROPEC); float* ROPES = (float*)(ws + WS_ROPES);
     bf16_t* WIN = (bf16_t*)(ws + WS_WIN); bf16_t* WBA = (bf16_t*)(ws + WS_WBA); bf16_t* WBB = (bf16_t*)(ws + WS_WBB); bf16_t* WO = (bf16_t*)(ws + WS_WO);
     bf16_t* WUP = (bf16_t*)(ws + WS_WUP); bf16_t* WDN = (bf16_t*)(ws + WS_WDN);
+    float* SA = (float*)(ws + WS_SA); float* SB = (float*)(ws + WS_SB); unsigned* CM = (unsigned*)(ws + WS_CM);
     bf16_t* H = (bf16_t*)(ws + WS_H); bf16_t* Z = H; bf16_t* F = H;
     bf16_t* OAB = (bf16_t*)(ws + WS_OAB); bf16_t* H2 = OAB;
     bf16_t* QKVG = (bf16_t*)(ws + WS_QKVG); bf16_t* Y = (bf16_t*)(ws + WS_Y); bf16_t* ACT = (bf16_t*)(ws + WS_ACT); bf16_t* HALO = (bf16_t*)(ws + WS_HALO);
@@ -681,7 +724,13 @@
             if (r < I_BR) { p0_transpose_item<0>(args.in[I_WBA], 1024, DM, WBA, scr, r, lane); continue; } r -= I_BR;
             if (r < I_BR) { p0_transpose_item<0>(args.in[I_WBB], 1024, DM, WBB, scr, r, lane); continue; } r -= I_BR;
             if (r < I_O) { p0_transpose_item<0>(args.in[I_WO], DM, DM, WO, scr, r, lane); continue; } r -= I_O;
-            if (r < I_UP) { p0_transpose_item<2>(args.in[I_WUP], DM, DUP, WUP, scr, r, lane); continue; } r -= I_UP;
+            if (r < I_UP) {
+                const float* W = args.in[I_WUP]; const int nblk = DUP / 32, kb = r / nblk, nb = r % nblk, k0 = 64 * kb, n0 = 32 * nb; float mx = 0.f;
+#pragma unroll
+                for (int i = 0; i < 32; ++i) { const int kk = 2 * i + (lane >> 5); mx = fmaxf(mx, fabsf(__builtin_nontemporal_load(W + (size_t)(k0 + kk) * DUP + n0 + (lane & 31)))); }
+                mx = fmaxf(mx, __shfl_xor(mx, 32));
+                if (lane < 32) atomicMax(CM + dest_row<2>(n0 + lane), __float_as_uint(mx));
+                continue; } r -= I_UP;
             p0_transpose_item<0>(args.in[I_WDN], DFF, DM, WDN, scr, r, lane);
         }
         __syncthreads();
@@ -690,6 +739,32 @@
 
     for (int rep_ = 0; rep_ < NREP(1); ++rep_) if (IN(1)) {
         int tid = threadIdx.x; asm volatile("" : "+v"(tid)); const int lane = tid & 63; (void)lane;
+        {
+            LAS float* scr = (LAS float*)(lds + wave * 16384);
+            const float* W = args.in[I_WUP]; unsigned char* W8 = (unsigned char*)WUP;
+            constexpr int NI = (DM / 64) * (DUP / 32);
+            for (int it = gw; it < NI; it += NGW) {
+                const int nblk = DUP / 32, kb = it / nblk, nb = it % nblk, k0 = 64 * kb, n0 = 32 * nb;
+                float tv[32];
+#pragma unroll
+                for (int i = 0; i < 32; ++i) { const int kk = 2 * i + (lane >> 5); tv[i] = __builtin_nontemporal_load(W + (size_t)(k0 + kk) * DUP + n0 + (lane & 31)); }
+#pragma unroll
+                for (int i = 0; i < 32; ++i) { const int kk = 2 * i + (lane >> 5); scr[kk * 33 + (lane & 31)] = tv[i]; }
+                asm volatile("s_waitcnt lgkmcnt(0)" ::: "memory");
+#pragma unroll
+                for (int ps = 0; ps < 2; ++ps) { const int n = (lane >> 2) + 16 * ps, kq = lane & 3; const int dest = dest_row<2>(n0 + n);
+                    const float cmax = __uint_as_float(CM[dest]); const float inv = cmax > 0.f ? 127.0f / cmax : 0.f;
+                    const LAS float* sp = scr + (16 * kq) * 33 + n;
+                    u32x4 o;
+                    o.x = pack_i8x4(sp[0 * 33] * inv, sp[1 * 33] * inv, sp[2 * 33] * inv, sp[3 * 33] * inv);
+                    o.y = pack_i8x4(sp[4 * 33] * inv, sp[5 * 33] * inv, sp[6 * 33] * inv, sp[7 * 33] * inv);
+                    o.z = pack_i8x4(sp[8 * 33] * inv, sp[9 * 33] * inv, sp[10 * 33] * inv, sp[11 * 33] * inv);
+                    o.w = pack_i8x4(sp[12 * 33] * inv, sp[13 * 33] * inv, sp[14 * 33] * inv, sp[15 * 33] * inv);
+                    *(u32x4*)(W8 + (size_t)dest * DM + k0 + 16 * kq) = o;
+                    if (kb == 0 && kq == 0) SB[dest] = cmax * (1.0f / 127.0f); }
+                asm volatile("s_waitcnt lgkmcnt(0)" ::: "memory");
+            }
+        }
         const float* x = args.in[I_X]; const float* ctx = args.in[I_CTX]; const float* g = args.in[I_GAPRE];
 #define P1_LOAD(V, R) do { const f32x4* xr_ = (const f32x4*)(srcb + (size_t)(R) * DM) + lane; \
         _Pragma("unroll") for (int j = 0; j < 8; ++j) V[j] = __builtin_nontemporal_load(xr_ + 64 * j); } while (0)
@@ -768,9 +843,13 @@
             const f32x4 yv = {bf_lo(VY[j].x), bf_hi(VY[j].x), bf_lo(VY[j].y), bf_hi(VY[j].y)}; \
             VX[j] = VX[j] + A1[j] * (yv * rstd_); \
             s2_ += (VX[j].x * VX[j].x + VX[j].y * VX[j].y) + (VX[j].z * VX[j].z + VX[j].w * VX[j].w); } \
-        const float rstd2_ = 1.0f / sqrtf(wave_sum(s2_) * (1.0f / DM) + EPS); u32x2* hr_ = (u32x2*)(H2 + (size_t)(M) * DM) + lane; \
-        _Pragma("unroll") for (int j = 0; j < 8; ++j) { const f32x4 hv = (VX[j] * rstd2_) * A2[j] + B2[j]; \
-            u32x2 w; w.x = cvt_pk_bf16(hv.x, hv.y); w.y = cvt_pk_bf16(hv.z, hv.w); hr_[64 * j] = w; } } while (0)
+        const float rstd2_ = 1.0f / sqrtf(wave_sum(s2_) * (1.0f / DM) + EPS); float hm_ = 0.f; \
+        _Pragma("unroll") for (int j = 0; j < 8; ++j) { const f32x4 hv = (VX[j] * rstd2_) * A2[j] + B2[j]; VX[j] = hv; \
+            hm_ = fmaxf(fmaxf(hm_, fmaxf(fabsf(hv.x), fabsf(hv.y))), fmaxf(fabsf(hv.z), fabsf(hv.w))); } \
+        hm_ = wave_max(hm_); const float inv_ = hm_ > 0.f ? 127.0f / hm_ : 0.f; \
+        unsigned* hr_ = (unsigned*)((unsigned char*)H2 + (size_t)(M) * DM) + lane; \
+        _Pragma("unroll") for (int j = 0; j < 8; ++j) hr_[64 * j] = pack_i8x4(VX[j].x * inv_, VX[j].y * inv_, VX[j].z * inv_, VX[j].w * inv_); \
+        if (lane == 0) SA[M] = hm_ * (1.0f / 127.0f); } while (0)
         for (int b = 0; b < NBATCH; ++b) {
             const float* mb = MOD + b * NMOD; const int mend = (b + 1) * SEQ;
             f32x4 A1[8], A2[8], B2[8];
@@ -787,8 +866,8 @@
     SEAM(6);
 
     for (int rep_ = 0; rep_ < NREP(7); ++rep_) if (IN(7)) {
-        pg8::Gemm g{H2, WUP, DM, DM, DM, H2, WUP}; pg8::Order S; S.init(MTOK / 256, DUP / 256, G, bid, 0);
-        pg8::EpiUp E{ACT, HALO, args.in[I_CONVW], args.in[I_CONVB]};
+        pg8::Gemm g{H2, WUP, DM / 2, DM / 2, DM / 2, H2, WUP}; pg8::Order S; S.init(MTOK / 256, DUP / 256, G, bid, 0);
+        pg8::EpiUp E{ACT, HALO, args.in[I_CONVW], args.in[I_CONVB], SA, SB};
         pg8::gemm_phase<pg8::EpiUp, pg8::Order, true, true>(lds, g, S, E);
     }
     SEAM(7);
@@ -887,6 +966,7 @@
     }
     if (grid < 0) return;
     if (hipMemsetAsync(d_ws, 0, CTL_ZERO_BYTES, stream) != hipSuccess) { fprintf(stderr, "kernel_launch: memset failed\n"); return; }
+    if (hipMemsetAsync((char*)d_ws + WS_CM, 0, 64 * 1024, stream) != hipSuccess) { fprintf(stderr, "kernel_launch: memset 2 failed\n"); return; }
     Args a{};
     for (int i = 0; i < 20; ++i) a.in[i] = (const float*)d_in[i];
     a.out = (float*)d_out; a.ws = (unsigned char*)d_ws;
```

Result: faster. 3.702 ms, median of 3 (-13.9%).
